# Optimization experiments

Measured on AMD Instinct MI355X. Metric: run time of the kernel, lower is better.

## Reference

```python
"""One inference step of a hybrid diffusion / flow-matching backbone (DEPTH = 4 interleaved layers).

Layer i uses token mixer (i mod 3): 0 = bidirectional S5 diagonal SSM (+GLU),
1 = chunked gMLP spatial gating, 2 = short gated convolution. Each mixer is followed
by a squared-ReLU MLP. Every sub-layer is pre-RMSNorm with adaLN shift/scale/gate from
SiLU(cond) through a per-layer linear map. Latent tokens are modulated by c (per request)
and context tokens by the learned c_ctx. Context tokens read only context tokens. Latent
S5 scans start from the final context scan state of the same direction. Conv and chunk-MLP
mixers treat context and latent as separate sequences.

Inputs:
  x_prompt      (BATCH, SEQ, D_MODEL)            context tokens of new requests (group i)
  x_sample      (DEC_BATCH, DEC_SEQ, D_MODEL)    noisy latent grid tokens (group ii)
  state_ssm_re  (DEC_BATCH, N_SSM_LAYERS, 2, SSM_GROUPS, SSM_STATE)  cached final context
  state_ssm_im  (same)                            S5 states (real / imag), dir 0 = fwd, 1 = bwd
  c             (DEC_BATCH, D_MODEL)             conditioning vectors of group (ii)
  c_ctx         (D_MODEL,)                       learned context modulation vector
  ... weights.
Outputs (tuple):
  y_prompt      (BATCH, SEQ, D_MODEL)
  y_sample      (DEC_BATCH, DEC_SEQ, D_MODEL)
  new_state_re  (BATCH, N_SSM_LAYERS, 2, SSM_GROUPS, SSM_STATE)
  new_state_im  (BATCH, N_SSM_LAYERS, 2, SSM_GROUPS, SSM_STATE)
"""
import math
import jax, jax.numpy as jnp
from jax import lax

D_MODEL = 1024
BATCH = 32
SEQ = 256
DEPTH = 4
DEC_BATCH = 4
DEC_SEQ = 1024

GRID_W = 64
N_MIXERS = 3
N_SSM_LAYERS = (DEPTH + 2) // 3
N_GMLP_LAYERS = (DEPTH + 1) // 3
N_CONV_LAYERS = DEPTH // 3

SSM_WIDTH = D_MODEL
SSM_GROUP = 16
SSM_GROUPS = SSM_WIDTH // SSM_GROUP
SSM_STATE = 64
N_DIR = 2
DT_MIN = 1e-3
DT_MAX = 1e-1

GMLP_WIDTH = 2 * D_MODEL
GMLP_CHUNK = 128
GMLP_GROUP_DIM = 128
GMLP_GROUPS = GMLP_WIDTH // GMLP_GROUP_DIM

CONV_WIDTH = 3
FFN_HIDDEN = 4 * D_MODEL
N_MOD = 6
EPS = 1e-6


def rms_norm(x, g):
    xf = x.astype(jnp.float32)
    y = xf * lax.rsqrt(jnp.mean(xf * xf, axis=-1, keepdims=True) + EPS)
    return (y * g.astype(jnp.float32)).astype(x.dtype)


def layer_norm_plain(x):
    xf = x.astype(jnp.float32)
    mu = jnp.mean(xf, axis=-1, keepdims=True)
    xc = xf - mu
    return (xc * lax.rsqrt(jnp.mean(xc * xc, axis=-1, keepdims=True) + EPS)).astype(x.dtype)


def adaln(cond, w, b):
    m = jax.nn.silu(cond) @ w + b
    return jnp.split(m[:, None, :], N_MOD, axis=-1)


def modulate(h, shift, scale):
    return h * (1.0 + scale) + shift


def grid_pos_embed(n_tokens):
    rows = n_tokens // GRID_W
    t = jnp.arange(rows * GRID_W)
    r = (t // GRID_W).astype(jnp.float32)
    col = (t % GRID_W).astype(jnp.float32)
    quarter = D_MODEL // 4
    freq = 1.0 / (10000.0 ** (jnp.arange(quarter, dtype=jnp.float32) / quarter))
    ar = r[:, None] * freq
    ac = col[:, None] * freq
    return jnp.concatenate([jnp.sin(ar), jnp.cos(ar), jnp.sin(ac), jnp.cos(ac)], axis=-1)


def cmul(ar, ai, br, bi):
    return ar * br - ai * bi, ar * bi + ai * br


def _scan_combine(e1, e2):
    a1r, a1i, b1r, b1i = e1
    a2r, a2i, b2r, b2i = e2
    ar, ai = cmul(a2r, a2i, a1r, a1i)
    br, bi = cmul(a2r, a2i, b1r, b1i)
    return ar, ai, br + b2r, bi + b2i


def zoh(lam_re, lam_im, log_dt, b_re, b_im):
    dt = jnp.exp(log_dt.astype(jnp.float32))[..., None]
    lr = lam_re.astype(jnp.float32)
    li = lam_im.astype(jnp.float32)
    mag = jnp.exp(lr * dt)
    ab_re = mag * jnp.cos(li * dt)
    ab_im = mag * jnp.sin(li * dt)
    den = lr * lr + li * li
    nr, ni = cmul(ab_re - 1.0, ab_im, lr, -li)
    f_re, f_im = nr / den, ni / den
    bb_re, bb_im = cmul(f_re[..., None], f_im[..., None], b_re.astype(jnp.float32), b_im.astype(jnp.float32))
    return ab_re, ab_im, bb_re, bb_im


def ssm_mixer(h, w_in, lam_re, lam_im, log_dt, b_re, b_im, c_re, c_im, d_skip, w_out, h0_re, h0_im):
    """Bidirectional S5 over positions. h (B,L,D). h0 (B,2,G,N) or None (zero start).
    Returns output (B,L,D) and per-direction state sequences (B,L,G,N) re/im."""
    bsz, length, _ = h.shape
    u = (h @ w_in).astype(jnp.float32)
    ug = u.reshape(bsz, length, SSM_GROUPS, SSM_GROUP)
    ab_re, ab_im, bb_re, bb_im = zoh(lam_re, lam_im, log_dt, b_re, b_im)
    bu_re = jnp.einsum('blgp,kgnp->kblgn', ug, bb_re)
    bu_im = jnp.einsum('blgp,kgnp->kblgn', ug, bb_im)
    y = d_skip.astype(jnp.float32) * u
    states = []
    for k, rev in ((0, False), (1, True)):
        a_re = jnp.broadcast_to(ab_re[k][None, None], bu_re[k].shape)
        a_im = jnp.broadcast_to(ab_im[k][None, None], bu_im[k].shape)
        acr, aci, sr, si = lax.associative_scan(_scan_combine, (a_re, a_im, bu_re[k], bu_im[k]), reverse=rev, axis=1)
        if h0_re is not None:
            pr, pim = cmul(acr, aci, h0_re[:, k][:, None].astype(jnp.float32), h0_im[:, k][:, None].astype(jnp.float32))
            sr, si = sr + pr, si + pim
        yk = (jnp.einsum('blgn,gpn->blgp', sr, c_re[k].astype(jnp.float32))
              - jnp.einsum('blgn,gpn->blgp', si, c_im[k].astype(jnp.float32)))
        y = y + yk.reshape(bsz, length, SSM_WIDTH)
        states.append((sr, si))
    z = jax.nn.gelu(y.astype(h.dtype))
    a, g = jnp.split(z @ w_out, 2, axis=-1)
    return a * jax.nn.sigmoid(g), states[0], states[1]


def gmlp_mixer(h, w_in, w_s, b_s, w_out):
    bsz, length, _ = h.shape
    z = jax.nn.gelu(h @ w_in)
    u, v = jnp.split(z, 2, axis=-1)
    v = layer_norm_plain(v)
    vc = v.reshape(bsz, length // GMLP_CHUNK, GMLP_CHUNK, GMLP_GROUPS, GMLP_GROUP_DIM)
    s = jnp.einsum('gpq,bcqgd->bcpgd', w_s, vc) + b_s.T[None, None, :, :, None]
    return (u * s.reshape(bsz, length, GMLP_WIDTH)) @ w_out


def conv_mixer(h, w_in, conv_w, w_out):
    gb, gc, xh = jnp.split(h @ w_in, 3, axis=-1)
    y = lax.conv_general_dilated(gc * xh, conv_w[:, None, :], window_strides=(1,),
                                 padding=((CONV_WIDTH // 2, CONV_WIDTH // 2),),
                                 dimension_numbers=('NWC', 'WIO', 'NWC'),
                                 feature_group_count=D_MODEL)
    return (gb * y) @ w_out


def sqrelu_ffn(h, w1, w2):
    return jnp.square(jax.nn.relu(h @ w1)) @ w2


def setup_inputs(seed: int = 0) -> dict:
    key = jax.random.key(seed)
    ks = jax.random.split(key, 32)
    f32 = jnp.float32

    def nrm(k, shape, scale):
        return jax.random.normal(k, shape, f32) * scale

    n_idx = jnp.arange(SSM_STATE, dtype=f32)
    ssm_shape = (N_SSM_LAYERS, N_DIR, SSM_GROUPS, SSM_STATE)
    return {
        "x_prompt": nrm(ks[0], (BATCH, SEQ, D_MODEL), 1.0),
        "x_sample": nrm(ks[1], (DEC_BATCH, DEC_SEQ, D_MODEL), 1.0),
        "state_ssm_re": nrm(ks[2], (DEC_BATCH, N_SSM_LAYERS, N_DIR, SSM_GROUPS, SSM_STATE), 0.05),
        "state_ssm_im": nrm(ks[3], (DEC_BATCH, N_SSM_LAYERS, N_DIR, SSM_GROUPS, SSM_STATE), 0.05),
        "c": nrm(ks[4], (DEC_BATCH, D_MODEL), 1.0),
        "c_ctx": nrm(ks[5], (D_MODEL,), 1.0),
        "w_mod": nrm(ks[6], (DEPTH, D_MODEL, N_MOD * D_MODEL), 0.5 * D_MODEL ** -0.5),
        "b_mod": nrm(ks[7], (DEPTH, N_MOD * D_MODEL), 0.01),
        "g_mix": 1.0 + nrm(ks[8], (DEPTH, D_MODEL), 0.02),
        "g_ffn": 1.0 + nrm(ks[9], (DEPTH, D_MODEL), 0.02),
        "ffn_w1": nrm(ks[10], (DEPTH, D_MODEL, FFN_HIDDEN), D_MODEL ** -0.5),
        "ffn_w2": nrm(ks[11], (DEPTH, FFN_HIDDEN, D_MODEL), FFN_HIDDEN ** -0.5),
        "ssm_w_in": nrm(ks[12], (N_SSM_LAYERS, D_MODEL, SSM_WIDTH), D_MODEL ** -0.5),
        "ssm_lam_re": -0.5 + nrm(ks[13], ssm_shape, 0.01),
        "ssm_lam_im": math.pi * n_idx + nrm(ks[14], ssm_shape, 0.01),
        "ssm_log_dt": jax.random.uniform(ks[15], (N_SSM_LAYERS, N_DIR, SSM_GROUPS), f32,
                                         minval=math.log(DT_MIN), maxval=math.log(DT_MAX)),
        "ssm_b_re": nrm(ks[16], ssm_shape + (SSM_GROUP,), (2.0 * SSM_GROUP) ** -0.5),
        "ssm_b_im": nrm(ks[17], ssm_shape + (SSM_GROUP,), (2.0 * SSM_GROUP) ** -0.5),
        "ssm_c_re": nrm(ks[18], (N_SSM_LAYERS, N_DIR, SSM_GROUPS, SSM_GROUP, SSM_STATE), (2.0 * SSM_STATE) ** -0.5),
        "ssm_c_im": nrm(ks[19], (N_SSM_LAYERS, N_DIR, SSM_GROUPS, SSM_GROUP, SSM_STATE), (2.0 * SSM_STATE) ** -0.5),
        "ssm_d": nrm(ks[20], (N_SSM_LAYERS, SSM_WIDTH), 1.0),
        "ssm_w_out": nrm(ks[21], (N_SSM_LAYERS, SSM_WIDTH, 2 * D_MODEL), SSM_WIDTH ** -0.5),
        "gmlp_w_in": nrm(ks[22], (N_GMLP_LAYERS, D_MODEL, 2 * GMLP_WIDTH), D_MODEL ** -0.5),
        "gmlp_w_s": nrm(ks[23], (N_GMLP_LAYERS, GMLP_GROUPS, GMLP_CHUNK, GMLP_CHUNK), GMLP_CHUNK ** -0.5),
        "gmlp_b_s": 1.0 + nrm(ks[24], (N_GMLP_LAYERS, GMLP_GROUPS, GMLP_CHUNK), 0.02),
        "gmlp_w_out": nrm(ks[25], (N_GMLP_LAYERS, GMLP_WIDTH, D_MODEL), GMLP_WIDTH ** -0.5),
        "conv_w_in": nrm(ks[26], (N_CONV_LAYERS, D_MODEL, 3 * D_MODEL), D_MODEL ** -0.5),
        "conv_w": nrm(ks[27], (N_CONV_LAYERS, CONV_WIDTH, D_MODEL), CONV_WIDTH ** -0.5),
        "conv_w_out": nrm(ks[28], (N_CONV_LAYERS, D_MODEL, D_MODEL), D_MODEL ** -0.5),
        "g_final": 1.0 + nrm(ks[29], (D_MODEL,), 0.02),
    }


def reference(x_prompt, x_sample, state_ssm_re, state_ssm_im, c, c_ctx, w_mod, b_mod, g_mix, g_ffn,
              ffn_w1, ffn_w2, ssm_w_in, ssm_lam_re, ssm_lam_im, ssm_log_dt, ssm_b_re, ssm_b_im,
              ssm_c_re, ssm_c_im, ssm_d, ssm_w_out, gmlp_w_in, gmlp_w_s, gmlp_b_s, gmlp_w_out,
              conv_w_in, conv_w, conv_w_out, g_final):
    xp = x_prompt
    n_lat = x_sample.shape[1]
    xs = x_sample + grid_pos_embed(n_lat).astype(x_sample.dtype)[None]
    cond_p = c_ctx[None, :]
    new_re, new_im = [], []
    for i in range(DEPTH):
        kind, j = i % N_MIXERS, i // N_MIXERS
        mp = adaln(cond_p, w_mod[i], b_mod[i])
        ms = adaln(c, w_mod[i], b_mod[i])
        hp = modulate(rms_norm(xp, g_mix[i]), mp[0], mp[1])
        hs = modulate(rms_norm(xs, g_mix[i]), ms[0], ms[1])
        if kind == 0:
            sp = (ssm_w_in[j], ssm_lam_re[j], ssm_lam_im[j], ssm_log_dt[j], ssm_b_re[j], ssm_b_im[j],
                  ssm_c_re[j], ssm_c_im[j], ssm_d[j], ssm_w_out[j])
            op, (fr, fi), (br, bi) = ssm_mixer(hp, *sp, None, None)
            os_, _, _ = ssm_mixer(hs, *sp, state_ssm_re[:, j], state_ssm_im[:, j])
            new_re.append(jnp.stack([fr[:, -1], br[:, 0]], axis=1))
            new_im.append(jnp.stack([fi[:, -1], bi[:, 0]], axis=1))
        elif kind == 1:
            op = gmlp_mixer(hp, gmlp_w_in[j], gmlp_w_s[j], gmlp_b_s[j], gmlp_w_out[j])
            os_ = gmlp_mixer(hs, gmlp_w_in[j], gmlp_w_s[j], gmlp_b_s[j], gmlp_w_out[j])
        else:
            op = conv_mixer(hp, conv_w_in[j], conv_w[j], conv_w_out[j])
            os_ = conv_mixer(hs, conv_w_in[j], conv_w[j], conv_w_out[j])
        xp = xp + mp[2] * op.astype(xp.dtype)
        xs = xs + ms[2] * os_.astype(xs.dtype)
        xp = xp + mp[5] * sqrelu_ffn(modulate(rms_norm(xp, g_ffn[i]), mp[3], mp[4]), ffn_w1[i], ffn_w2[i])
        xs = xs + ms[5] * sqrelu_ffn(modulate(rms_norm(xs, g_ffn[i]), ms[3], ms[4]), ffn_w1[i], ffn_w2[i])
    y_prompt = rms_norm(xp, g_final)
    y_sample = rms_norm(xs, g_final)
    return (y_prompt, y_sample, jnp.stack(new_re, axis=1), jnp.stack(new_im, axis=1))
```

## Files before the change

### kernel.hip

```cpp
#include <hip/hip_runtime.h>
#include <cstdio>
#include <cstdint>
#include <hip/hip_cooperative_groups.h>
namespace mk {
namespace cg = cooperative_groups;
#define LAS __attribute__((address_space(3)))
#define GAS __attribute__((address_space(1)))
typedef unsigned short bf16_t;
typedef short bf16x8 __attribute__((ext_vector_type(8)));
typedef short s16x4 __attribute__((ext_vector_type(4)));
typedef float f32x4 __attribute__((ext_vector_type(4)));
typedef float f32x2 __attribute__((ext_vector_type(2)));
typedef unsigned u32x4 __attribute__((ext_vector_type(4)));
typedef unsigned u32x2 __attribute__((ext_vector_type(2)));

constexpr int D = 1024, M = 12288, MP = 8192, FF = 4096, NCH = 768;
constexpr float EPS = 1e-6f;
constexpr int BM = 256, BK = 64, HALF = 128, HTB = HALF * BK * 2, STAGE_BYTES = 8 * HTB, NXCD = 8, WGM = 8;

typedef __bf16 bf16x2_t __attribute__((ext_vector_type(2)));
__device__ __forceinline__ unsigned cvt_pk_bf16(float lo, float hi) { const f32x2 v = {lo, hi}; const bf16x2_t b = __builtin_convertvector(v, bf16x2_t); return __builtin_bit_cast(unsigned, b); }
__device__ __forceinline__ unsigned f2bf(float f) { unsigned u = __builtin_bit_cast(unsigned, f); return (u + 0x7fffu + ((u >> 16) & 1u)) >> 16; }
__device__ __forceinline__ float bf_lo(unsigned w) { return __uint_as_float(w << 16); }
__device__ __forceinline__ float bf_hi(unsigned w) { return __uint_as_float(w & 0xffff0000u); }
__device__ __forceinline__ float rcp_f(float x) { return __builtin_amdgcn_rcpf(x); }
__device__ __forceinline__ float rsq_f(float x) { return __builtin_amdgcn_rsqf(x); }
__device__ __forceinline__ float gelu_tanh(float x) {
    const float t = x * x * (0.044715f * -2.0f * 0.7978845608028654f * 1.4426950408889634f) + (-2.0f * 0.7978845608028654f * 1.4426950408889634f);
    return x * rcp_f(1.0f + __builtin_amdgcn_exp2f(x * t));
}
__device__ __forceinline__ float sigmoid_f(float x) { return rcp_f(1.0f + __builtin_amdgcn_exp2f(x * -1.4426950408889634f)); }
__device__ __forceinline__ int cond_of_pm(int pm) { return pm < 32 ? 0 : 1 + ((pm - 32) >> 2); }
__device__ __forceinline__ int cond_of_row(int row) { return row < MP ? 0 : 1 + ((row - MP) >> 10); }

__host__ __device__ __forceinline__ int lds_byte(int r, int c) { const int st = (r >> 4) * 2 + (c >> 5), rr = r & 15, cc = c & 31, ob = rr * 64 + cc * 2; return st * 1024 + (ob ^ (((ob >> 9) & 1) << 5)); }
__host__ __device__ __forceinline__ void stage_rc(int b, int& R, int& C) { const int st = b / 1024, sb = b % 1024, swz = sb ^ (((sb >> 9) & 1) << 5); R = (st >> 1) * 16 + swz / 64; C = (st & 1) * 32 + (swz % 64) / 2; }
__host__ __device__ __forceinline__ int perm32(int rho) { const int n = rho >> 4, i = rho & 15; return 8 * (i >> 2) + 4 * n + (i & 3); }

struct Unit { int pm, pn; };
struct Gemm { const GAS char* A; const GAS char* Bt; int K; int lda; int ldb; size_t kstepA, hstepA, tstepA; };
struct ARowMajor { static __device__ __forceinline__ unsigned voff(int R, int C, int lda) { return (unsigned)(R * lda + C) * 2u; } };
struct AGroupChunk { static __device__ __forceinline__ unsigned voff(int R, int C, int) { return (unsigned)((((C >> 4) * NCH + (R >> 4)) * 256) + (R & 15) * 16 + (C & 15)) * 2u; } };
__device__ inline Gemm gemm_rowmajor(const GAS void* A, int lda, const GAS void* Bt, int ldb, int K) {
    Gemm g; g.A = (const GAS char*)A; g.Bt = (const GAS char*)Bt; g.K = K; g.lda = lda; g.ldb = ldb; g.kstepA = BK * 2; g.hstepA = (size_t)HALF * lda * 2; g.tstepA = 2 * g.hstepA; return g; }
__device__ inline Gemm gemm_groupchunk(const GAS void* A, const GAS void* Bt, int ldb, int K) {
    Gemm g; g.A = (const GAS char*)A; g.Bt = (const GAS char*)Bt; g.K = K; g.lda = 0; g.ldb = ldb; g.kstepA = (size_t)4 * NCH * 256 * 2; g.hstepA = 8 * 256 * 2; g.tstepA = 16 * 256 * 2; return g; }

struct StaticOrder {
    int nM, nN, nwg, G, c;
    __host__ __device__ void init(int M_, int N_, int G_, int c_) { nM = M_ / BM; nN = N_ / BM; nwg = nM * nN; G = G_; c = c_; }
    __host__ __device__ bool next(int i, Unit& u) const {
        const long L = (long)i * G + c; if (L >= nwg) return false;
        int wgid = (int)L; { const int q = nwg / NXCD, r = nwg % NXCD, xcd = wgid % NXCD, off = wgid / NXCD; wgid = (xcd < r ? xcd * (q + 1) : r * (q + 1) + (xcd - r) * q) + off; }
        const int nig = WGM * nN, gid = wgid / nig, fm = gid * WGM, gsz = (nM - fm) < WGM ? (nM - fm) : WGM;
        u.pm = fm + ((wgid % nig) % gsz); u.pn = (wgid % nig) / gsz; return true;
    }
};
struct SsmOrder {
    int G, c;
    __host__ __device__ bool next(int i, Unit& u) const { const int L = i * G + c; if (L >= 192) return false; u.pm = L; u.pn = L / 3; return true; }
};

template <class Epi, class AL, class Sched>
__device__ __forceinline__ void gemm_phase(LAS unsigned char* lds, const Gemm g, const Sched& S, const Epi& E) {
    int tid = threadIdx.x; asm volatile("" : "+v"(tid));
    const int wid = __builtin_amdgcn_readfirstlane(tid >> 6), lane = tid & 63, wr = wid >> 2, wc = wid & 3, fr = lane & 15, fq = lane >> 4;
    const int K = g.K, nt = K / BK;
    unsigned voffA[2], voffB[2];
#pragma unroll
    for (int i = 0; i < 2; ++i) { int R, C; stage_rc(tid * 16 + i * 8192, R, C); const int Rb = Epi::PERM ? ((R & ~31) + perm32(R & 31)) : R;
        voffA[i] = AL::voff(R, C, g.lda); voffB[i] = (unsigned)(Rb * g.ldb + C) * 2u; }
    const size_t kstepA = g.kstepA, hstepA = g.hstepA, tstepA = g.tstepA;
    const size_t kstepB = (size_t)(BK * 2), hstepB = (size_t)HALF * g.ldb * 2, tstepB = 2 * hstepB;
    const unsigned ldsw = (unsigned)wid * 1024u;
    const int aoff = lds_byte(wr * 64 + fr, fq * 8), boff = lds_byte(wc * 32 + fr, fq * 8);
#define PG8_SA(b, h) (((b) * 2 + (h)) * HTB)
#define PG8_SB(b, h) ((4 + (b) * 2 + (h)) * HTB)
#define PG8_STAGE(bufoff, gbase, voff) do { _Pragma("unroll") for (int _i = 0; _i < 2; ++_i) \
        __builtin_amdgcn_global_load_lds((const GAS unsigned*)((const GAS char*)(gbase) + (voff)[_i]), (LAS unsigned*)(lds + (bufoff) + ldsw + _i * 8192), 16, 0, 0); } while (0)
#define PG8_LDA(dst, b, h) do { _Pragma("unroll") for (int m = 0; m < 4; ++m) _Pragma("unroll") for (int k = 0; k < 2; ++k) dst[m][k] = *(const LAS bf16x8*)(lds + PG8_SA(b, h) + aoff + m * 2048 + k * 1024); } while (0)
#define PG8_LDB(dst, b, h) do { _Pragma("unroll") for (int n = 0; n < 2; ++n) _Pragma("unroll") for (int k = 0; k < 2; ++k) dst[n][k] = *(const LAS bf16x8*)(lds + PG8_SB(b, h) + boff + n * 2048 + k * 1024); } while (0)
#define PG8_MMA(ai, bj, At, Bt) do { __builtin_amdgcn_s_setprio(1); _Pragma("unroll") for (int m = 0; m < 4; ++m) _Pragma("unroll") for (int n = 0; n < 2; ++n) _Pragma("unroll") for (int k = 0; k < 2; ++k) \
        acc[ai][bj][m][n] = __builtin_amdgcn_mfma_f32_16x16x32_bf16(Bt[n][k], At[m][k], acc[ai][bj][m][n], 0, 0, 0); __builtin_amdgcn_s_setprio(0); } while (0)
#define PG8_WAIT_V(n) asm volatile("s_waitcnt vmcnt(" #n ")" ::: "memory")
#define PG8_WAIT_L(n) asm volatile("s_waitcnt lgkmcnt(" #n ")" ::: "memory")
#define PG8_BAR __builtin_amdgcn_s_barrier()
#define PG8_SCHED __builtin_amdgcn_sched_barrier(0)
    Unit cur, nxt; int ui = 0;
    if (!S.next(0, cur)) return;
    f32x4 acc[2][2][4][2];
#pragma unroll
    for (int a = 0; a < 2; ++a)
#pragma unroll
        for (int b = 0; b < 2; ++b)
#pragma unroll
            for (int m = 0; m < 4; ++m)
#pragma unroll
                for (int n = 0; n < 2; ++n) acc[a][b][m][n] = (f32x4){0.f, 0.f, 0.f, 0.f};
    bf16x8 At[4][2], B0[2][2], B1[2][2];
    const GAS char* cA = g.A + (size_t)cur.pm * tstepA; const GAS char* cB = g.Bt + (size_t)cur.pn * tstepB;
    PG8_STAGE(PG8_SB(0, 0), cB, voffB); PG8_STAGE(PG8_SB(0, 1), cB + hstepB, voffB); PG8_STAGE(PG8_SA(0, 0), cA, voffA); PG8_STAGE(PG8_SA(0, 1), cA + hstepA, voffA);
    if (wr == 1) PG8_BAR;
    PG8_WAIT_V(2); PG8_BAR;
    PG8_STAGE(PG8_SB(1, 0), cB + kstepB, voffB); PG8_STAGE(PG8_SA(1, 0), cA + kstepA, voffA); PG8_STAGE(PG8_SB(1, 1), cB + hstepB + kstepB, voffB);
    PG8_WAIT_V(6); PG8_BAR;
    for (;;) {
        const bool has_next = S.next(ui + 1, nxt);
        const GAS char* nA = has_next ? g.A + (size_t)nxt.pm * tstepA : cA; const GAS char* nB = has_next ? g.Bt + (size_t)nxt.pn * tstepB : cB;
        for (int t = 0; t < nt; t += 2) {
            const bool last = (t == nt - 2);
            const GAS char* a1 = cA + (size_t)(t + 1) * kstepA;
            const GAS char* a2 = last ? nA : cA + (size_t)(t + 2) * kstepA; const GAS char* b2 = last ? nB : cB + (size_t)(t + 2) * kstepB;
            const GAS char* a3 = a2 + kstepA; const GAS char* b3 = b2 + kstepB;
            PG8_LDB(B0, 0, 0); PG8_LDB(B1, 0, 1); PG8_SCHED; PG8_LDA(At, 0, 0); PG8_STAGE(PG8_SA(1, 1), a1 + hstepA, voffA);
            PG8_WAIT_V(8); PG8_WAIT_L(0); PG8_BAR; PG8_MMA(0, 0, At, B0); PG8_MMA(0, 1, At, B1); PG8_BAR; PG8_SCHED;
            PG8_LDA(At, 0, 1); PG8_STAGE(PG8_SB(0, 0), b2, voffB); PG8_STAGE(PG8_SB(0, 1), b2 + hstepB, voffB); PG8_STAGE(PG8_SA(0, 0), a2, voffA);
            PG8_WAIT_V(8); PG8_WAIT_L(0); PG8_BAR; PG8_MMA(1, 0, At, B0); PG8_MMA(1, 1, At, B1); PG8_BAR; PG8_SCHED;
            PG8_LDB(B0, 1, 0); PG8_LDB(B1, 1, 1); PG8_SCHED; PG8_LDA(At, 1, 0); PG8_STAGE(PG8_SA(0, 1), a2 + hstepA, voffA);
            PG8_WAIT_V(8); PG8_WAIT_L(0); PG8_BAR; PG8_MMA(0, 0, At, B0); PG8_MMA(0, 1, At, B1); PG8_BAR; PG8_SCHED;
            PG8_LDA(At, 1, 1); PG8_STAGE(PG8_SB(1, 0), b3, voffB); PG8_STAGE(PG8_SB(1, 1), b3 + hstepB, voffB); PG8_STAGE(PG8_SA(1, 0), a3, voffA);
            PG8_WAIT_V(8); PG8_WAIT_L(0); PG8_BAR; PG8_MMA(1, 0, At, B0); PG8_MMA(1, 1, At, B1); PG8_BAR; PG8_SCHED;
        }
        if (wr == 0) PG8_BAR;
        if constexpr (!Epi::AFTER_DRAIN) E(acc, cur, wr, wc, fr, fq);
        if (!has_next) break;
#pragma unroll
        for (int a = 0; a < 2; ++a)
#pragma unroll
            for (int b = 0; b < 2; ++b)
#pragma unroll
                for (int m = 0; m < 4; ++m)
#pragma unroll
                    for (int n = 0; n < 2; ++n) acc[a][b][m][n] = (f32x4){0.f, 0.f, 0.f, 0.f};
        cur = nxt; cA = nA; cB = nB; ++ui;
        if (wr == 1) PG8_BAR;
    }
    PG8_WAIT_V(0);
    PG8_BAR;
    if constexpr (Epi::AFTER_DRAIN) E.fused(acc, cur, wr, wc, fr, fq, lds, tid);
#undef PG8_SA
#undef PG8_SB
#undef PG8_STAGE
#undef PG8_LDA
#undef PG8_LDB
#undef PG8_MMA
#undef PG8_WAIT_V
#undef PG8_WAIT_L
#undef PG8_BAR
#undef PG8_SCHED
}

typedef const f32x4 (&AccRef)[2][2][4][2];

__device__ __forceinline__ void load_rstd(const GAS float* rowss, int ns, int row0, int fq, float (&rs)[2][4]) {
    f32x4 a[2][4];
#pragma unroll
    for (int ai = 0; ai < 2; ++ai)
#pragma unroll
        for (int m = 0; m < 4; ++m) { const GAS f32x4* p = (const GAS f32x4*)(rowss + (size_t)(row0 + ai * HALF + m * 16) * 32) + fq; a[ai][m] = p[0] + p[4]; }
#pragma unroll
    for (int ai = 0; ai < 2; ++ai)
#pragma unroll
        for (int m = 0; m < 4; ++m) { float t = (a[ai][m][0] + a[ai][m][1]) + (a[ai][m][2] + a[ai][m][3]); t += __shfl_xor(t, 16); t += __shfl_xor(t, 32);
            rs[ai][m] = rsq_f(t * (1.0f / D) + EPS); }
}

template <int ACT> struct EpiIn {
    static constexpr bool PERM = true, AFTER_DRAIN = false;
    GAS bf16_t* O; int ldc; const GAS float* rowss; int ns; const GAS float* sw; int swld; GAS float* vstat;
    __device__ __forceinline__ void operator()(AccRef acc, const Unit& u, int wr, int wc, int fr, int fq) const {
        const int row0 = u.pm * BM + wr * 64 + fr, col0 = u.pn * BM + wc * 32 + 8 * fq;
        float rs[2][4]; load_rstd(rowss, ns, row0, fq, rs);
        const GAS float* swp = sw + (unsigned)(cond_of_pm(u.pm) * swld + col0);
        const bool stats = ACT == 2 && u.pn >= 8;
#pragma unroll
        for (int bj = 0; bj < 2; ++bj) {
            const f32x4 b0 = *(const GAS f32x4*)(swp + bj * HALF), b1 = *(const GAS f32x4*)(swp + bj * HALF + 4);
#pragma unroll
            for (int ai = 0; ai < 2; ++ai)
#pragma unroll
                for (int m = 0; m < 4; ++m) {
                    const unsigned r = (unsigned)(row0 + ai * HALF + m * 16);
                    f32x4 v0 = acc[ai][bj][m][0] * rs[ai][m] + b0, v1 = acc[ai][bj][m][1] * rs[ai][m] + b1;
                    if (ACT == 1) {
#pragma unroll
                        for (int j = 0; j < 4; ++j) { const float a = fmaxf(v0[j], 0.f), b = fmaxf(v1[j], 0.f); v0[j] = a * a; v1[j] = b * b; } }
                    if (ACT == 2) {
#pragma unroll
                        for (int j = 0; j < 4; ++j) { v0[j] = gelu_tanh(v0[j]); v1[j] = gelu_tanh(v1[j]); } }
                    u32x4 w; w.x = cvt_pk_bf16(v0[0], v0[1]); w.y = cvt_pk_bf16(v0[2], v0[3]); w.z = cvt_pk_bf16(v1[0], v1[1]); w.w = cvt_pk_bf16(v1[2], v1[3]);
                    *(GAS u32x4*)(O + (r * (unsigned)ldc + (unsigned)(col0 + bj * HALF))) = w;
                    if (ACT == 2) { if (stats) {
                        float a = (v0[0] + v0[1]) + (v0[2] + v0[3]) + (v1[0] + v1[1]) + (v1[2] + v1[3]);
                        float b = (v0[0] * v0[0] + v0[1] * v0[1]) + (v0[2] * v0[2] + v0[3] * v0[3]) + (v1[0] * v1[0] + v1[1] * v1[1]) + (v1[2] * v1[2] + v1[3] * v1[3]);
                        a += __shfl_xor(a, 16); a += __shfl_xor(a, 32); b += __shfl_xor(b, 16); b += __shfl_xor(b, 32);
                        if (fq == 0) *(GAS f32x2*)(vstat + (r * 64u + (unsigned)(((u.pn - 8) * 2 + bj) * 4 + wc)) * 2u) = (f32x2){a, b}; } }
                }
        }
    }
};
struct EpiU {
    static constexpr bool PERM = true, AFTER_DRAIN = false;
    GAS bf16_t* UgS; const GAS float* rowss; const GAS float* sw;
    __device__ __forceinline__ void operator()(AccRef acc, const Unit& u, int wr, int wc, int fr, int fq) const {
        const int row0 = u.pm * BM + wr * 64 + fr, col0 = u.pn * BM + wc * 32 + 8 * fq;
        float rs[2][4]; load_rstd(rowss, 16, row0, fq, rs);
        const GAS float* swp = sw + (size_t)cond_of_pm(u.pm) * 1024 + col0;
#pragma unroll
        for (int bj = 0; bj < 2; ++bj) {
            const f32x4 b0 = *(const GAS f32x4*)(swp + bj * HALF), b1 = *(const GAS f32x4*)(swp + bj * HALF + 4);
            const int g = (col0 + bj * HALF) >> 4, p0 = (col0 & 15);
#pragma unroll
            for (int ai = 0; ai < 2; ++ai)
#pragma unroll
                for (int m = 0; m < 4; ++m) {
                    const f32x4 v0 = acc[ai][bj][m][0] * rs[ai][m] + b0, v1 = acc[ai][bj][m][1] * rs[ai][m] + b1;
                    u32x4 w; w.x = cvt_pk_bf16(v0[0], v0[1]); w.y = cvt_pk_bf16(v0[2], v0[3]); w.z = cvt_pk_bf16(v1[0], v1[1]); w.w = cvt_pk_bf16(v1[2], v1[3]);
                    const int chunk = u.pm * 16 + ai * 8 + wr * 4 + m;
                    *(GAS u32x4*)(UgS + ((size_t)g * NCH + chunk) * 512 + fr * 16 + p0) = w;
                }
        }
    }
};
struct EpiScan {
    static constexpr bool PERM = true, AFTER_DRAIN = true;
    GAS bf16_t* UgS; const GAS float* lamT; const GAS float* h0_re; const GAS float* h0_im; GAS float* new_re; GAS float* new_im; int j;
    static __device__ __forceinline__ int lidx(int row, int col) { return row * 128 + ((((col >> 2) ^ row) & 31) << 2) + (col & 3); }
    __device__ __forceinline__ void fused(AccRef acc, const Unit& u, int wr, int wc, int fr, int fq, LAS unsigned char* lds, int tid) const {
        LAS float* T = (LAS float*)lds;
        const int g = u.pn, mt = u.pm - 3 * g, n = tid & 63, slot = __builtin_amdgcn_readfirstlane(tid >> 6);
        const int len = mt < 2 ? 16 : 64, nsq = mt < 2 ? 2 : (slot < 4 ? 1 : 0), sl0 = mt < 2 ? slot * 2 : slot;
#pragma unroll 1
        for (int k = 0; k < 2; ++k) {
#pragma unroll
            for (int ai = 0; ai < 2; ++ai)
#pragma unroll
                for (int m = 0; m < 4; ++m) { const int row = ai * HALF + wr * 64 + m * 16 + fr;
#pragma unroll
                    for (int nn = 0; nn < 2; ++nn) { const int col = wc * 32 + 8 * fq + 4 * nn; *(LAS f32x4*)(T + lidx(row, col)) = k == 0 ? acc[ai][0][m][nn] : acc[ai][1][m][nn]; } }
            __syncthreads();
            const float lr = lamT[(((unsigned)j * 64 + g) * 2 + k) * 128 + 2 * n], li = lamT[(((unsigned)j * 64 + g) * 2 + k) * 128 + 2 * n + 1];
            for (int q = 0; q < nsq; ++q) {
                const int sl = sl0 + q, r0 = sl * len;
                float sr = 0.f, si = 0.f;
                if (mt == 2) { const unsigned o = ((((unsigned)sl * 2 + j) * 2 + k) * 64 + g) * 64 + n; sr = h0_re[o]; si = h0_im[o]; }
                GAS bf16_t* so = UgS + ((size_t)g * NCH + mt * 256) * 512 + 256 + k * 128 + n;
                for (int i = 0; i < len; ++i) {
                    const int row = k == 0 ? r0 + i : r0 + len - 1 - i;
                    so[(unsigned)row * 512u] = (bf16_t)f2bf(sr); so[(unsigned)row * 512u + 64u] = (bf16_t)f2bf(si);
                    const float ar = T[lidx(row, n)], ai2 = T[lidx(row, 64 + n)];
                    const float nr = lr * sr - li * si + ar, ni = lr * si + li * sr + ai2; sr = nr; si = ni;
                }
                if (mt < 2) { const unsigned o = ((((unsigned)(mt * 16 + sl) * 2 + j) * 2 + k) * 64 + g) * 64 + n; new_re[o] = sr; new_im[o] = si; }
            }
            __syncthreads();
        }
    }
};
struct EpiY {
    static constexpr bool PERM = true, AFTER_DRAIN = false;
    GAS bf16_t* Zg;
    __device__ __forceinline__ void operator()(AccRef acc, const Unit& u, int wr, int wc, int fr, int fq) const {
        const int row0 = u.pm * BM + wr * 64 + fr, col0 = wc * 32 + 8 * fq;
#pragma unroll
        for (int ai = 0; ai < 2; ++ai)
#pragma unroll
            for (int m = 0; m < 4; ++m) { GAS bf16_t* rp = Zg + (size_t)(row0 + ai * HALF + m * 16) * 256 + col0;
#pragma unroll
                for (int bj = 0; bj < 2; ++bj) { const f32x4 v0 = acc[ai][bj][m][0], v1 = acc[ai][bj][m][1];
                    u32x4 w; w.x = cvt_pk_bf16(gelu_tanh(v0[0]), gelu_tanh(v0[1])); w.y = cvt_pk_bf16(gelu_tanh(v0[2]), gelu_tanh(v0[3]));
                    w.z = cvt_pk_bf16(gelu_tanh(v1[0]), gelu_tanh(v1[1])); w.w = cvt_pk_bf16(gelu_tanh(v1[2]), gelu_tanh(v1[3]));
                    *(GAS u32x4*)(rp + bj * HALF) = w; } }
    }
};
template <bool GATED> struct EpiRes {
    static constexpr bool PERM = true, AFTER_DRAIN = false;
    GAS float* X; GAS bf16_t* XN; const GAS float* gate; const GAS float* gsn; GAS float* rowss_next;
    __device__ __forceinline__ void operator()(AccRef acc, const Unit& u, int wr, int wc, int fr, int fq) const {
        constexpr int NB = GATED ? 1 : 2;
        const int row0 = u.pm * BM + wr * 64 + fr, col0 = u.pn * (GATED ? HALF : BM) + wc * 32 + 8 * fq;
        const int ci = cond_of_pm(u.pm);
#pragma unroll
        for (int bj = 0; bj < NB; ++bj) {
            const int col = col0 + bj * HALF;
            const f32x4 g0 = *(const GAS f32x4*)(gate + (size_t)ci * 6144 + col), g1 = *(const GAS f32x4*)(gate + (size_t)ci * 6144 + col + 4);
            f32x4 n0 = {0.f, 0.f, 0.f, 0.f}, n1 = n0;
            if (gsn) { n0 = *(const GAS f32x4*)(gsn + ci * 1024 + col); n1 = *(const GAS f32x4*)(gsn + ci * 1024 + col + 4); }
#pragma unroll
            for (int ai = 0; ai < 2; ++ai) {
                f32x4 xv[4][2];
#pragma unroll
                for (int m = 0; m < 4; ++m) { const GAS float* xp = X + (size_t)(row0 + ai * HALF + m * 16) * D + col; xv[m][0] = *(const GAS f32x4*)xp; xv[m][1] = *(const GAS f32x4*)(xp + 4); }
#pragma unroll
                for (int m = 0; m < 4; ++m) {
                    GAS float* xp = X + (size_t)(row0 + ai * HALF + m * 16) * D + col;
                    f32x4 v0 = acc[ai][bj][m][0], v1 = acc[ai][bj][m][1];
                    if (GATED) { const f32x4 q0 = acc[ai][1][m][0], q1 = acc[ai][1][m][1];
#pragma unroll
                        for (int j = 0; j < 4; ++j) { v0[j] *= sigmoid_f(q0[j]); v1[j] *= sigmoid_f(q1[j]); } }
                    const f32x4 x0 = xv[m][0] + g0 * v0, x1 = xv[m][1] + g1 * v1;
                    *(GAS f32x4*)xp = x0; *(GAS f32x4*)(xp + 4) = x1;
                    if (gsn) {
                        float a = (x0[0] * x0[0] + x0[1] * x0[1]) + (x0[2] * x0[2] + x0[3] * x0[3]) + (x1[0] * x1[0] + x1[1] * x1[1]) + (x1[2] * x1[2] + x1[3] * x1[3]);
                        const f32x4 y0 = x0 * n0, y1 = x1 * n1;
                        u32x4 w; w.x = cvt_pk_bf16(y0[0], y0[1]); w.y = cvt_pk_bf16(y0[2], y0[3]); w.z = cvt_pk_bf16(y1[0], y1[1]); w.w = cvt_pk_bf16(y1[2], y1[3]);
                        *(GAS u32x4*)(XN + (size_t)(row0 + ai * HALF + m * 16) * D + col) = w;
                        a += __shfl_xor(a, 16); a += __shfl_xor(a, 32);
                        if (fq == 0) rowss_next[(size_t)(row0 + ai * HALF + m * 16) * 32 + (GATED ? u.pn * 4 + wc : (u.pn * 2 + bj) * 4 + wc)] = a;
                    }
                }
            }
        }
    }
};

#define XB_TMO      128
#define XB_XCNT(j)  (256  + 64 * (j))
#define XB_XSUB(j)  (1280 + 64 * (j))
#define XB_XGEN(j)  (2304 + 64 * (j))
#define XB_TOP      3328
#define XB_TOPGEN   3392
#define XCD_BAR_WORDS 3456
#define XB_SPIN_CAP (1u << 18)
__device__ __forceinline__ unsigned xb_ld(GAS unsigned* p)              { return __hip_atomic_load(p, __ATOMIC_RELAXED, __HIP_MEMORY_SCOPE_AGENT); }
__device__ __forceinline__ unsigned xb_add(GAS unsigned* p, unsigned v) { return __hip_atomic_fetch_add(p, v, __ATOMIC_RELAXED, __HIP_MEMORY_SCOPE_AGENT); }
__device__ __forceinline__ unsigned xb_xcc_id() { return (unsigned)__builtin_amdgcn_s_getreg((3 << 11) | 20) & 0xFu; }
#define XB_SPIN(cond, bar) do { unsigned _sp = 0; while (cond) { __builtin_amdgcn_s_sleep(1); \
    if ((++_sp & 255u) == 0u) { if (xb_ld(&(bar)[XB_TMO])) break; if (_sp > XB_SPIN_CAP) { (void)xb_add(&(bar)[XB_TMO], 1u); break; } } } } while (0)
struct XcdBarrier { GAS unsigned* bar; unsigned x; volatile LAS unsigned* st; };
__device__ __forceinline__ XcdBarrier xcd_barrier_post(GAS unsigned* bar, volatile LAS unsigned* st) {
    XcdBarrier b; b.bar = bar; b.x = xb_xcc_id(); b.st = st;
    if (threadIdx.x == 0) (void)xb_add(&bar[XB_XCNT(b.x)], 1u);
    return b;
}
__device__ __forceinline__ void xcd_barrier_complete(GAS unsigned* bar, unsigned x, unsigned& nloc, unsigned& nx) {
    const unsigned G = gridDim.x * gridDim.y * gridDim.z;
    unsigned sum, cnt, mine, sp = 0u;
    for (;;) {
        sum = 0u; cnt = 0u;
#pragma unroll 1
        for (unsigned j = 0; j < 16; ++j) { const unsigned c = xb_ld(&bar[XB_XCNT(j)]); sum += c; cnt += (c > 0u) ? 1u : 0u; }
        mine = xb_ld(&bar[XB_XCNT(x)]);
        if (sum == G) break;
        __builtin_amdgcn_s_sleep(1);
        if ((++sp & 255u) == 0u) { if (xb_ld(&bar[XB_TMO])) break; if (sp > XB_SPIN_CAP) { (void)xb_add(&bar[XB_TMO], 1u); break; } }
    }
    nloc = mine > 0u ? mine : 1u; nx = cnt > 0u ? cnt : 1u;
}
__device__ __forceinline__ void xcd_barrier(const XcdBarrier& b) {
    asm volatile("s_waitcnt vmcnt(0)" ::: "memory");
    __syncthreads();
    if (threadIdx.x == 0) {
        GAS unsigned* bar = b.bar; unsigned bx_ = b.x;
        asm volatile("" : "+s"(bar), "+s"(bx_));
        __builtin_amdgcn_s_waitcnt(0);
        unsigned nloc = b.st[0], nx = b.st[1];
        if (nloc == 0u) { xcd_barrier_complete(bar, bx_, nloc, nx); b.st[0] = nloc; b.st[1] = nx; }
        const unsigned old = xb_add(&bar[XB_XSUB(bx_)], 1u);
        const unsigned gen = old / nloc;
        if (old + 1u == (gen + 1u) * nloc) {
            __builtin_amdgcn_fence(__ATOMIC_RELEASE, "agent");
            asm volatile("s_waitcnt vmcnt(0)" ::: "memory");
            const unsigned og = xb_add(&bar[XB_TOP], 1u);
            const unsigned tg = og / nx;
            if (og + 1u == (tg + 1u) * nx) xb_add(&bar[XB_TOPGEN], 1u);
            else XB_SPIN(xb_ld(&bar[XB_TOPGEN]) == tg, bar);
            __builtin_amdgcn_fence(__ATOMIC_ACQUIRE, "agent");
            xb_add(&bar[XB_XGEN(bx_)], 1u);
            asm volatile("s_waitcnt vmcnt(0)" ::: "memory");
        } else {
            XB_SPIN(xb_ld(&bar[XB_XGEN(bx_)]) == gen, bar);
            __builtin_amdgcn_fence(__ATOMIC_ACQUIRE, "agent");
            asm volatile("s_waitcnt vmcnt(0)" ::: "memory");
        }
    }
    __syncthreads();
}

constexpr size_t MiB = 1u << 20;
constexpr size_t WS_CTL = 0, CTL_BYTES = 2 * MiB;
constexpr int CW_BAR = 4096;
constexpr size_t WS_TAB = 2 * MiB;
constexpr size_t TAB_GSA = WS_TAB, TAB_GSB = TAB_GSA + 4 * 5 * 1024 * 4, TAB_SWA = TAB_GSB + 4 * 5 * 1024 * 4, TAB_SWB = TAB_SWA + 4 * 5 * 4096 * 4, TAB_LAMT = TAB_SWB + 4 * 5 * 4096 * 4;
static_assert(TAB_LAMT + 2 * 64 * 2 * 64 * 2 * 4 <= 4 * MiB, "tables");
constexpr size_t WS_W1 = 4 * MiB, WS_W2 = 36 * MiB, WS_SWIN = 68 * MiB, WS_SWOUT = 72 * MiB, WS_GWIN = 80 * MiB, WS_GWOUT = 88 * MiB, WS_GWS = 92 * MiB,
                 WS_CWIN = 93 * MiB, WS_CWOUT = 99 * MiB, WS_BTY = 101 * MiB, WS_BTS = 133 * MiB;
constexpr size_t WS_XN = 149 * MiB;
constexpr size_t WS_R = 173 * MiB;
constexpr size_t WS_R2 = 269 * MiB;
constexpr size_t WS_ROWSS = 317 * MiB;
constexpr size_t WS_VSTAT = 329 * MiB;
constexpr size_t WS_MODS = 335 * MiB;
constexpr size_t WS_END = 336 * MiB;

constexpr int LDS_BYTES = 147456;
constexpr int MISC_OFF = STAGE_BYTES;

struct Args { const float* in[30]; float* out; unsigned char* ws; int ph_lo, ph_hi; };

__device__ __forceinline__ unsigned pk2(float lo, float hi) { return f2bf(lo) | (f2bf(hi) << 16); }
__device__ __forceinline__ float wave_sum(float v) {
#pragma unroll
    for (int o = 1; o < 64; o <<= 1) v += __shfl_xor(v, o);
    return v;
}
template <int MAP> __device__ __forceinline__ int rowmap(int n) {
    if (MAP == 1) { const int half = n >> 10, c = n & 1023; return (c >> 7) * 256 + half * 128 + (c & 127); }
    return n;
}
template <int MAP> __device__ __forceinline__ void transpose_item(const GAS float* W, int K, int N, GAS bf16_t* WT, LAS float* scr, int item, int lane) {
    const int nblk = N / 32, kb = item / nblk, nb = item % nblk, k0 = 64 * kb, n0 = 32 * nb;
    float wv[32];
#pragma unroll
    for (int i = 0; i < 32; ++i) wv[i] = W[(size_t)(k0 + 2 * i + (lane >> 5)) * N + n0 + (lane & 31)];
#pragma unroll
    for (int i = 0; i < 32; ++i) scr[(2 * i + (lane >> 5)) * 33 + (lane & 31)] = wv[i];
    asm volatile("s_waitcnt lgkmcnt(0)" ::: "memory");
    const int c = lane & 7;
#pragma unroll
    for (int j = 0; j < 4; ++j) { const int n = (lane >> 3) + 8 * j; const LAS float* s = scr + (8 * c) * 33 + n;
        u32x4 o; o.x = pk2(s[0 * 33], s[1 * 33]); o.y = pk2(s[2 * 33], s[3 * 33]); o.z = pk2(s[4 * 33], s[5 * 33]); o.w = pk2(s[6 * 33], s[7 * 33]);
        *(GAS u32x4*)(WT + (size_t)rowmap<MAP>(n0 + n) * K + k0 + 8 * c) = o; }
    asm volatile("s_waitcnt lgkmcnt(0)" ::: "memory");
}

__device__ __forceinline__ void ssm_build(const Args& a, int j, int g, LAS unsigned char* lds, GAS unsigned char* ws) {
    const int tid = threadIdx.x;
    LAS float* PR = (LAS float*)lds;
    LAS float* PI = PR + 2 * 17 * 64;
    LAS float* BR = PI + 2 * 17 * 64;
    LAS float* BI = BR + 2 * 64 * 16;
    LAS float* CR = BI + 2 * 64 * 16;
    LAS float* CI = CR + 2 * 16 * 64;
    LAS float* WR = CI + 2 * 16 * 64;
    LAS float* WI = WR + 2 * 64 * 16;
    LAS float* KT = WI + 2 * 64 * 16;
    const GAS float* lam_re = ((const GAS float*)a.in[13]); const GAS float* lam_im = ((const GAS float*)a.in[14]); const GAS float* log_dt = ((const GAS float*)a.in[15]);
    const GAS float* b_re = ((const GAS float*)a.in[16]); const GAS float* b_im = ((const GAS float*)a.in[17]); const GAS float* c_re = ((const GAS float*)a.in[18]); const GAS float* c_im = ((const GAS float*)a.in[19]); const GAS float* dsk = ((const GAS float*)a.in[20]);
    __syncthreads();
    if (tid < 128) {
        const int k = tid >> 6, n = tid & 63, pidx = (j * 2 + k) * 64 + g;
        const float dt = expf(log_dt[pidx]);
        const float lr = lam_re[pidx * 64 + n], li = lam_im[pidx * 64 + n];
        for (int e = 0; e <= 16; ++e) { const float mag = expf((float)e * lr * dt); float sn, cs; sincosf((float)e * (li * dt), &sn, &cs); PR[(k * 17 + e) * 64 + n] = mag * cs; PI[(k * 17 + e) * 64 + n] = mag * sn; }
        const float mag = expf(lr * dt); const float abr = mag * cosf(li * dt), abi = mag * sinf(li * dt);
        const float den = lr * lr + li * li;
        const float nr = (abr - 1.0f) * lr + abi * li, ni = -(abr - 1.0f) * li + abi * lr;
        const float fr = nr / den, fi = ni / den;
        for (int p = 0; p < 16; ++p) { const float br = b_re[((size_t)pidx * 64 + n) * 16 + p], bi = b_im[((size_t)pidx * 64 + n) * 16 + p];
            BR[(k * 64 + n) * 16 + p] = fr * br - fi * bi; BI[(k * 64 + n) * 16 + p] = fr * bi + fi * br; }
        GAS float* lamT = (GAS float*)(ws + TAB_LAMT) + (((size_t)j * 64 + g) * 2 + k) * 128;
        lamT[2 * n] = PR[(k * 17 + 16) * 64 + n]; lamT[2 * n + 1] = PI[(k * 17 + 16) * 64 + n];
    }
    for (int i = tid; i < 2048; i += 512) { const int k = i >> 10, r = i & 1023; const size_t o = ((size_t)(j * 2 + k) * 64 + g) * 1024 + r; CR[i] = c_re[o]; CI[i] = c_im[o]; }
    __syncthreads();
    {
        const int k = tid >> 8, po = (tid >> 4) & 15, pi = tid & 15;
        for (int e = 0; e < 16; ++e) {
            for (int i = tid; i < 2048; i += 512) { const int kk = i >> 10, n = (i >> 4) & 63; const float pr = PR[(kk * 17 + e) * 64 + n], pim = PI[(kk * 17 + e) * 64 + n];
                WR[i] = pr * BR[i] - pim * BI[i]; WI[i] = pr * BI[i] + pim * BR[i]; }
            __syncthreads();
            float s = 0.f;
#pragma unroll 8
            for (int n = 0; n < 64; ++n) s += CR[(k * 16 + po) * 64 + n] * WR[(k * 64 + n) * 16 + pi] - CI[(k * 16 + po) * 64 + n] * WI[(k * 64 + n) * 16 + pi];
            KT[((k * 16 + e) * 16 + po) * 16 + pi] = s;
            __syncthreads();
        }
    }
    GAS bf16_t* BtY = (GAS bf16_t*)(ws + WS_BTY) + ((size_t)j * 64 + g) * 256 * 512;
    GAS bf16_t* BtS = (GAS bf16_t*)(ws + WS_BTS) + ((size_t)j * 64 + g) * 256 * 256;
    for (int pc = tid; pc < 256 * 32; pc += 512) {
        const int row = pc >> 5, kc = (pc & 31) * 8, t = row >> 4, po = row & 15, s = kc >> 4, pi0 = kc & 15;
        float v[8];
#pragma unroll
        for (int q = 0; q < 8; ++q) { const int pi = pi0 + q; float x = 0.f;
            if (s <= t) x += KT[((0 * 16 + (t - s)) * 16 + po) * 16 + pi];
            if (s >= t) x += KT[((1 * 16 + (s - t)) * 16 + po) * 16 + pi];
            if (s == t && pi == po) x += dsk[j * 1024 + g * 16 + po];
            v[q] = x; }
        u32x4 o; o.x = pk2(v[0], v[1]); o.y = pk2(v[2], v[3]); o.z = pk2(v[4], v[5]); o.w = pk2(v[6], v[7]);
        *(GAS u32x4*)(BtY + (size_t)row * 512 + kc) = o;
    }
    for (int pc = tid; pc < 256 * 32; pc += 512) {
        const int row = pc >> 5, kc = (pc & 31) * 8, t = row >> 4, po = row & 15, k = kc >> 7, ri = (kc >> 6) & 1, n0 = kc & 63;
        const int e = k == 0 ? t + 1 : 16 - t;
        float v[8];
#pragma unroll
        for (int q = 0; q < 8; ++q) { const int n = n0 + q; const float cr = CR[(k * 16 + po) * 64 + n], cim = CI[(k * 16 + po) * 64 + n], pr = PR[(k * 17 + e) * 64 + n], pim = PI[(k * 17 + e) * 64 + n];
            v[q] = ri == 0 ? (cr * pr - cim * pim) : -(cr * pim + cim * pr); }
        u32x4 o; o.x = pk2(v[0], v[1]); o.y = pk2(v[2], v[3]); o.z = pk2(v[4], v[5]); o.w = pk2(v[6], v[7]);
        *(GAS u32x4*)(BtY + (size_t)row * 512 + 256 + kc) = o;
    }
    for (int pc = tid; pc < 256 * 32; pc += 512) {
        const int row = pc >> 5, kc = (pc & 31) * 8, k = row >> 7, ri = (row >> 6) & 1, n = row & 63, s = kc >> 4, pi0 = kc & 15;
        const int e = k == 0 ? 15 - s : s;
        const float pr = PR[(k * 17 + e) * 64 + n], pim = PI[(k * 17 + e) * 64 + n];
        float v[8];
#pragma unroll
        for (int q = 0; q < 8; ++q) { const float br = BR[(k * 64 + n) * 16 + pi0 + q], bi = BI[(k * 64 + n) * 16 + pi0 + q]; v[q] = ri == 0 ? (pr * br - pim * bi) : (pr * bi + pim * br); }
        u32x4 o; o.x = pk2(v[0], v[1]); o.y = pk2(v[2], v[3]); o.z = pk2(v[4], v[5]); o.w = pk2(v[6], v[7]);
        *(GAS u32x4*)(BtS + (size_t)row * 256 + kc) = o;
    }
    __syncthreads();
}

__device__ __forceinline__ void mods_task(const Args& a, GAS float* mods, LAS unsigned char* lds, int task, int tid) {
    const int cg = task % 48, l = task / 48, wave = tid >> 6, lane = tid & 63, half = lane >> 5, c4 = lane & 31;
    const GAS float* c = ((const GAS float*)a.in[4]); const GAS float* c_ctx = ((const GAS float*)a.in[5]); const GAS float* w_mod = ((const GAS float*)a.in[6]); const GAS float* b_mod = ((const GAS float*)a.in[7]);
    LAS float* sil = (LAS float*)lds;
    LAS float* red = sil + 5 * 1024;
    __syncthreads();
    for (int i = tid; i < 5 * 1024; i += 512) { const int ci = i >> 10, k = i & 1023; const float v = ci == 0 ? c_ctx[k] : c[(ci - 1) * 1024 + k]; sil[i] = v / (1.0f + expf(-v)); }
    __syncthreads();
    const GAS float* w = w_mod + ((size_t)l * 1024 + wave * 128 + half) * 6144 + cg * 128 + c4 * 4;
    f32x4 acc[5];
#pragma unroll
    for (int ci = 0; ci < 5; ++ci) acc[ci] = (f32x4){0.f, 0.f, 0.f, 0.f};
#pragma unroll 1
    for (int b = 0; b < 2; ++b) {
        f32x4 wv[32];
#pragma unroll
        for (int i = 0; i < 32; ++i) wv[i] = *(const GAS f32x4*)(w + (size_t)(b * 64 + 2 * i) * 6144);
#pragma unroll
        for (int i = 0; i < 32; ++i) { const int k = wave * 128 + b * 64 + 2 * i + half;
#pragma unroll
            for (int ci = 0; ci < 5; ++ci) acc[ci] += wv[i] * sil[ci * 1024 + k]; }
    }
#pragma unroll
    for (int ci = 0; ci < 5; ++ci) {
#pragma unroll
        for (int q = 0; q < 4; ++q) acc[ci][q] += __shfl_xor(acc[ci][q], 32);
        if (half == 0) *(LAS f32x4*)(red + (wave * 5 + ci) * 128 + c4 * 4) = acc[ci]; }
    __syncthreads();
    for (int i = tid; i < 5 * 128; i += 512) { const int ci = i >> 7, cc = i & 127; float t = 0.f;
#pragma unroll
        for (int wv2 = 0; wv2 < 8; ++wv2) t += red[(wv2 * 5 + ci) * 128 + cc];
        mods[((size_t)l * 5 + ci) * 6144 + cg * 128 + cc] = t + b_mod[l * 6144 + cg * 128 + cc]; }
}

__device__ __forceinline__ void xinit_row(const Args& a, GAS float* X, int row, int lane) {
    GAS f32x4* o = (GAS f32x4*)(X + (size_t)row * D) + lane;
    if (row < MP) { const GAS f32x4* s = (const GAS f32x4*)(((const GAS float*)a.in[0]) + (size_t)row * D) + lane;
#pragma unroll
        for (int q = 0; q < 4; ++q) o[64 * q] = s[64 * q];
        return; }
    const GAS f32x4* s = (const GAS f32x4*)(((const GAS float*)a.in[1]) + (size_t)(row - MP) * D) + lane;
    const int t = (row - MP) & 1023; const float rr = (float)(t >> 6), cc = (float)(t & 63);
    float freq[4];
#pragma unroll
    for (int e = 0; e < 4; ++e) freq[e] = expf(-(float)(4 * lane + e) * (9.210340371976184f / 256.0f));
    f32x4 v[4];
#pragma unroll
    for (int q = 0; q < 4; ++q) v[q] = s[64 * q];
#pragma unroll
    for (int e = 0; e < 4; ++e) { float sr, cr, sc, cc2; sincosf(rr * freq[e], &sr, &cr); sincosf(cc * freq[e], &sc, &cc2); v[0][e] += sr; v[1][e] += cr; v[2][e] += sc; v[3][e] += cc2; }
#pragma unroll
    for (int q = 0; q < 4; ++q) o[64 * q] = v[q];
}


__device__ __forceinline__ void sw_job(const GAS float* mods, int l, int sidx, const GAS bf16_t* WT, int N, GAS float* dst, int dld, int wv, int nw, int lane) {
    float sh[5][16];
#pragma unroll
    for (int ci = 0; ci < 5; ++ci) { const GAS float* sp = mods + ((size_t)l * 5 + ci) * 6144 + sidx * 1024 + lane * 16;
#pragma unroll
        for (int q = 0; q < 4; ++q) { const f32x4 v = *(const GAS f32x4*)(sp + 4 * q); sh[ci][4 * q] = v[0]; sh[ci][4 * q + 1] = v[1]; sh[ci][4 * q + 2] = v[2]; sh[ci][4 * q + 3] = v[3]; } }
    for (int r = wv * 8; r < N; r += nw * 8) {
        u32x4 w0[8], w1[8];
#pragma unroll
        for (int nn = 0; nn < 8; ++nn) { w0[nn] = *(const GAS u32x4*)(WT + (size_t)(r + nn) * D + lane * 16); w1[nn] = *(const GAS u32x4*)(WT + (size_t)(r + nn) * D + lane * 16 + 8); }
#pragma unroll
        for (int nn = 0; nn < 8; ++nn) {
            const float wf[16] = {bf_lo(w0[nn].x), bf_hi(w0[nn].x), bf_lo(w0[nn].y), bf_hi(w0[nn].y), bf_lo(w0[nn].z), bf_hi(w0[nn].z), bf_lo(w0[nn].w), bf_hi(w0[nn].w),
                                  bf_lo(w1[nn].x), bf_hi(w1[nn].x), bf_lo(w1[nn].y), bf_hi(w1[nn].y), bf_lo(w1[nn].z), bf_hi(w1[nn].z), bf_lo(w1[nn].w), bf_hi(w1[nn].w)};
#pragma unroll
            for (int ci = 0; ci < 5; ++ci) { float t = 0.f;
#pragma unroll
                for (int q = 0; q < 16; ++q) t += wf[q] * sh[ci][q];
                t = wave_sum(t);
                if (lane == 0) dst[ci * dld + r + nn] = t; }
        }
    }
}
__device__ __forceinline__ void sw_mix_job(GAS unsigned char* ws, const GAS float* mods, int l, int wv, int nw, int lane) {
    GAS float* swA = (GAS float*)(ws + TAB_SWA);
    if (l == 0) sw_job(mods, 0, 0, (const GAS bf16_t*)(ws + WS_SWIN), 1024, swA, 1024, wv, nw, lane);
    else if (l == 1) sw_job(mods, 1, 0, (const GAS bf16_t*)(ws + WS_GWIN), 4096, swA + 1 * 5 * 4096, 4096, wv, nw, lane);
    else if (l == 2) sw_job(mods, 2, 0, (const GAS bf16_t*)(ws + WS_CWIN), 3072, swA + 2 * 5 * 4096, 3072, wv, nw, lane);
    else sw_job(mods, 3, 0, (const GAS bf16_t*)(ws + WS_SWIN) + (size_t)D * D, 1024, swA + 3 * 5 * 4096, 1024, wv, nw, lane);
}
__device__ __forceinline__ void sw_ffn_job(GAS unsigned char* ws, const GAS float* mods, int l, int wv, int nw, int lane) {
    sw_job(mods, l, 3, (const GAS bf16_t*)(ws + WS_W1) + (size_t)l * D * FF, 4096, (GAS float*)(ws + TAB_SWB) + l * 5 * 4096, 4096, wv, nw, lane);
}

constexpr int NPH = 28;
#ifndef MK_ALLCG
#define MK_ALLCG 0
#endif
__global__ void __launch_bounds__(512, 2) fwd(Args args) {
    extern __shared__ __attribute__((aligned(16))) unsigned char lds_raw[];
    LAS unsigned char* lds = (LAS unsigned char*)lds_raw;
    volatile LAS unsigned* MISC = (volatile LAS unsigned*)(lds + MISC_OFF);
    const int tid = threadIdx.x, lane = tid & 63, wave = __builtin_amdgcn_readfirstlane(tid >> 6);
    const int G = gridDim.x, bx = blockIdx.x, vcu = (G % 8 == 0) ? (bx % 8) * (G / 8) + bx / 8 : bx;
    GAS unsigned* ctl = (GAS unsigned*)((GAS unsigned char*)args.ws + WS_CTL);
    for (int u = tid; u < 64; u += 512) MISC[u] = 0u;
    __syncthreads();
    XcdBarrier bar = xcd_barrier_post(ctl + CW_BAR, MISC + 8);
#ifdef MK_RANGE
    const int lo = args.ph_lo, hi = args.ph_hi;
#else
    constexpr int lo = 0, hi = 23;
#endif
    int ph = 0;
#define IN_PH (lo <= ph && ph < hi)
#define SEAM() do { if (IN_PH && ph + 1 < hi) { if (ph == 0 || MK_ALLCG) cg::this_grid().sync(); else xcd_barrier(bar); } ++ph; } while (0)

    const int gw = vcu * 8 + wave, NGW = G * 8;
#define PH_PTRS() GAS unsigned char* ws = (GAS unsigned char*)args.ws; asm volatile("" : "+s"(ws)); \
    int tid_o_ = threadIdx.x; asm volatile("" : "+v"(tid_o_)); const int tid = tid_o_, lane = tid_o_ & 63; (void)tid; (void)lane; \
    GAS float* X = (GAS float*)args.out; GAS bf16_t* XN = (GAS bf16_t*)(ws + WS_XN); GAS float* mods = (GAS float*)(ws + WS_MODS); \
    GAS float* gsA = (GAS float*)(ws + TAB_GSA); GAS float* gsB = (GAS float*)(ws + TAB_GSB); GAS float* swA = (GAS float*)(ws + TAB_SWA); GAS float* swB = (GAS float*)(ws + TAB_SWB); \
    GAS float* rowss = (GAS float*)(ws + WS_ROWSS); GAS float* vstat = (GAS float*)(ws + WS_VSTAT); \
    GAS bf16_t* Hb = (GAS bf16_t*)(ws + WS_R); GAS bf16_t* UgS = (GAS bf16_t*)(ws + WS_R); GAS float* Sloc = (GAS float*)(ws + WS_R + 48 * MiB); GAS bf16_t* Zg = (GAS bf16_t*)(ws + WS_R + 48 * MiB); GAS bf16_t* A2 = (GAS bf16_t*)(ws + WS_R2); \
    (void)X; (void)XN; (void)mods; (void)gsA; (void)gsB; (void)swA; (void)swB; (void)rowss; (void)vstat; (void)Hb; (void)UgS; (void)Sloc; (void)Zg; (void)A2;
#define PH_LAYER() const GAS float* rs_mix = rowss + (size_t)(2 * layer) * M * 32; GAS float* rs_ffn = rowss + (size_t)(2 * layer + 1) * M * 32; GAS float* rs_next = rowss + (size_t)((2 * layer + 2) & 7) * M * 32; \
    const GAS float* modl = mods + (size_t)layer * 5 * 6144; (void)rs_mix; (void)rs_ffn; (void)rs_next; (void)modl;

    if (IN_PH) { PH_PTRS();
        const bool ssm_blk = bx < 128 && G == 256;
        if (G == 256) { if (bx < 128) ssm_build(args, bx >> 6, bx & 63, lds, ws); else for (int t = bx - 128; t < 192; t += 128) mods_task(args, mods, lds, t, tid); }
        else { for (int t = bx; t < 128; t += G) ssm_build(args, t >> 6, t & 63, lds, ws); for (int t = bx; t < 192; t += G) mods_task(args, mods, lds, t, tid); }
        __syncthreads();
        LAS float* scr = (LAS float*)(lds + wave * 16384);
        constexpr int I_W1 = 2048, I_W2 = 2048, I_SI = 512, I_SO = 1024, I_GI = 2048, I_GO = 1024, I_CI = 1536, I_CO = 512;
        constexpr int NT = 4 * I_W1 + 4 * I_W2 + 2 * I_SI + 2 * I_SO + I_GI + I_GO + I_CI + I_CO;
        const int nvw = G == 256 ? 3072 : NGW;
        const int vid0 = G == 256 ? (ssm_blk ? bx * 8 + wave : 1024 + ((bx - 128) * 8 + wave) * 2) : bx * 8 + wave;
        for (int rep = 0; rep < ((G == 256 && !ssm_blk) ? 2 : 1); ++rep)
        for (int it = vid0 + rep; it < NT; it += nvw) {
            int r = it;
            if (r < 4 * I_W1) { const int l = r / I_W1; transpose_item<0>(((const GAS float*)args.in[10]) + (size_t)l * D * FF, D, FF, (GAS bf16_t*)(ws + WS_W1) + (size_t)l * D * FF, scr, r % I_W1, lane); continue; } r -= 4 * I_W1;
            if (r < 4 * I_W2) { const int l = r / I_W2; transpose_item<0>(((const GAS float*)args.in[11]) + (size_t)l * D * FF, FF, D, (GAS bf16_t*)(ws + WS_W2) + (size_t)l * D * FF, scr, r % I_W2, lane); continue; } r -= 4 * I_W2;
            if (r < 2 * I_SI) { const int l = r / I_SI; transpose_item<0>(((const GAS float*)args.in[12]) + (size_t)l * D * D, D, D, (GAS bf16_t*)(ws + WS_SWIN) + (size_t)l * D * D, scr, r % I_SI, lane); continue; } r -= 2 * I_SI;
            if (r < 2 * I_SO) { const int l = r / I_SO; transpose_item<1>(((const GAS float*)args.in[21]) + (size_t)l * D * 2048, D, 2048, (GAS bf16_t*)(ws + WS_SWOUT) + (size_t)l * D * 2048, scr, r % I_SO, lane); continue; } r -= 2 * I_SO;
            if (r < I_GI) { transpose_item<0>(((const GAS float*)args.in[22]), D, 4096, (GAS bf16_t*)(ws + WS_GWIN), scr, r, lane); continue; } r -= I_GI;
            if (r < I_GO) { transpose_item<0>(((const GAS float*)args.in[25]), 2048, D, (GAS bf16_t*)(ws + WS_GWOUT), scr, r, lane); continue; } r -= I_GO;
            if (r < I_CI) { transpose_item<0>(((const GAS float*)args.in[26]), D, 3072, (GAS bf16_t*)(ws + WS_CWIN), scr, r, lane); continue; } r -= I_CI;
            transpose_item<0>(((const GAS float*)args.in[28]), D, D, (GAS bf16_t*)(ws + WS_CWOUT), scr, r, lane);
        }
        {
            const GAS float* s = ((const GAS float*)args.in[23]); GAS bf16_t* d = (GAS bf16_t*)(ws + WS_GWS);
            for (int i = (gw * 64 + lane) * 8; i < 16 * 128 * 128; i += NGW * 64 * 8) { const f32x4 a0 = *(const GAS f32x4*)(s + i), a1 = *(const GAS f32x4*)(s + i + 4);
                u32x4 o; o.x = pk2(a0[0], a0[1]); o.y = pk2(a0[2], a0[3]); o.z = pk2(a1[0], a1[1]); o.w = pk2(a1[2], a1[3]); *(GAS u32x4*)(d + i) = o; }
        }
        for (int row = gw; row < M; row += NGW) xinit_row(args, X, row, lane);
    }
    SEAM();
    if (IN_PH) { PH_PTRS();
        for (int i = gw * 64 + lane; i < 4 * 5 * 1024; i += NGW * 64) { const int l = i / 5120, ci = (i / 1024) % 5, c = i & 1023;
            const GAS float* md = mods + ((size_t)l * 5 + ci) * 6144;
            gsA[i] = ((const GAS float*)args.in[8])[l * 1024 + c] * (1.0f + md[1024 + c]); gsB[i] = ((const GAS float*)args.in[9])[l * 1024 + c] * (1.0f + md[4 * 1024 + c]); }
        sw_mix_job(ws, mods, 0, gw, NGW, lane);
        for (int row = gw; row < M; row += 3 * NGW) {
            const GAS float* gm = ((const GAS float*)args.in[8]);
            f32x4 v[3][4];
#pragma unroll
            for (int rr = 0; rr < 3; ++rr)
#pragma unroll
                for (int q = 0; q < 4; ++q) v[rr][q] = ((const GAS f32x4*)(X + (size_t)(row + rr * NGW) * D) + lane)[64 * q];
#pragma unroll
            for (int rr = 0; rr < 3; ++rr) {
                const int r = row + rr * NGW, ci = cond_of_row(r); const GAS float* md = mods + ((size_t)0 * 5 + ci) * 6144;
                float t = 0.f;
#pragma unroll
                for (int q = 0; q < 4; ++q) t += (v[rr][q][0] * v[rr][q][0] + v[rr][q][1] * v[rr][q][1]) + (v[rr][q][2] * v[rr][q][2] + v[rr][q][3] * v[rr][q][3]);
                t = wave_sum(t);
                if (lane < 32) rowss[(size_t)r * 32 + lane] = lane == 0 ? t : 0.f;
                GAS u32x2* o = (GAS u32x2*)(XN + (size_t)r * D) + lane;
#pragma unroll
                for (int q = 0; q < 4; ++q) { const int c = 256 * q + 4 * lane; const f32x4 gg = *(const GAS f32x4*)(gm + c), sc = *(const GAS f32x4*)(md + 1024 + c);
                    const f32x4 y = v[rr][q] * gg * (sc + 1.0f); u32x2 w; w.x = cvt_pk_bf16(y[0], y[1]); w.y = cvt_pk_bf16(y[2], y[3]); o[64 * q] = w; }
            }
        }
    }
    SEAM();
#pragma unroll 1
    for (int layer = 0; layer < 4; ++layer) {
        const int kind = layer % 3, j = layer / 3;
        if (kind == 0) {
            if (IN_PH) { PH_PTRS(); PH_LAYER(); const Gemm g = gemm_rowmajor(XN, D, (const GAS bf16_t*)(ws + WS_SWIN) + (size_t)j * D * D, D, D); StaticOrder S; S.init(M, D, G, bx);
                EpiU E{UgS, rs_mix, swA + layer * 5 * 4096}; gemm_phase<EpiU, ARowMajor, StaticOrder>(lds, g, S, E);
                if (layer == 0 && bx >= 192) sw_ffn_job(ws, mods, 0, (bx - 192) * 8 + wave, (G - 192) * 8, lane); }
            SEAM();
            if (IN_PH) { PH_PTRS(); PH_LAYER(); SsmOrder S{G, bx};
                { const Gemm g = gemm_rowmajor(UgS, 512, (const GAS bf16_t*)(ws + WS_BTS) + (size_t)j * 64 * 256 * 256, 256, 256);
                  EpiScan E{UgS, (const GAS float*)(ws + TAB_LAMT), ((const GAS float*)args.in[2]), ((const GAS float*)args.in[3]), (GAS float*)args.out + (size_t)M * D, (GAS float*)args.out + (size_t)M * D + 32 * 2 * 2 * 64 * 64, j};
                  gemm_phase<EpiScan, ARowMajor, SsmOrder>(lds, g, S, E); }
                asm volatile("s_waitcnt vmcnt(0)" ::: "memory"); __syncthreads(); __builtin_amdgcn_fence(__ATOMIC_ACQUIRE, "agent"); asm volatile("s_waitcnt vmcnt(0)" ::: "memory"); __syncthreads();
                { const Gemm g = gemm_rowmajor(UgS, 512, (const GAS bf16_t*)(ws + WS_BTY) + (size_t)j * 64 * 256 * 512, 512, 512);
                  EpiY E{Zg}; gemm_phase<EpiY, ARowMajor, SsmOrder>(lds, g, S, E); } }
            SEAM();
            if (IN_PH) { PH_PTRS(); PH_LAYER(); const Gemm g = gemm_groupchunk(Zg, (const GAS bf16_t*)(ws + WS_SWOUT) + (size_t)j * D * 2048, D, D); StaticOrder S; S.init(M, 2048, G, bx);
                EpiRes<true> E{X, XN, modl + 2 * 1024, gsB + layer * 5 * 1024, rs_ffn}; gemm_phase<EpiRes<true>, AGroupChunk, StaticOrder>(lds, g, S, E); }
            SEAM();
        } else if (kind == 1) {
            if (IN_PH) { PH_PTRS(); PH_LAYER(); const Gemm g = gemm_rowmajor(XN, D, (const GAS bf16_t*)(ws + WS_GWIN), D, D); StaticOrder S; S.init(M, 4096, G, bx);
                EpiIn<2> E{Hb, 4096, rs_mix, 16, swA + layer * 5 * 4096, 4096, vstat}; gemm_phase<EpiIn<2>, ARowMajor, StaticOrder>(lds, g, S, E); }
            SEAM();
            if (IN_PH) { PH_PTRS(); PH_LAYER();
                const GAS bf16_t* Wsb = (const GAS bf16_t*)(ws + WS_GWS); const GAS float* b_s = ((const GAS float*)args.in[24]);
                constexpr int VST = 288;
                for (int unit = vcu; unit < 96 * 16; unit += G) {
                    const int c = unit >> 4, g = unit & 15, row0 = c * 128;
                    __syncthreads();
                    LAS f32x2* mr = (LAS f32x2*)(lds + 128 * VST);
                    if (tid < 128) { const GAS f32x4* p = (const GAS f32x4*)(vstat + (size_t)(row0 + tid) * 128); float s1 = 0.f, s2 = 0.f;
#pragma unroll
                        for (int q = 0; q < 32; ++q) { const f32x4 v = p[q]; s1 += v[0] + v[2]; s2 += v[1] + v[3]; }
                        const float mu = s1 * (1.0f / 2048.0f), var = s2 * (1.0f / 2048.0f) - mu * mu; mr[tid] = (f32x2){mu, rsq_f(fmaxf(var, 0.f) + EPS)}; }
                    __syncthreads();
#pragma unroll
                    for (int i = 0; i < 4; ++i) { const int pc = tid + 512 * i, q = pc >> 4, d8 = pc & 15;
                        const u32x4 w = *(const GAS u32x4*)(Hb + (size_t)(row0 + q) * 4096 + 2048 + g * 128 + d8 * 8);
                        const f32x2 st = mr[q]; const float mu = st[0], rstd = st[1];
                        u32x4 o; o.x = cvt_pk_bf16((bf_lo(w.x) - mu) * rstd, (bf_hi(w.x) - mu) * rstd); o.y = cvt_pk_bf16((bf_lo(w.y) - mu) * rstd, (bf_hi(w.y) - mu) * rstd);
                        o.z = cvt_pk_bf16((bf_lo(w.z) - mu) * rstd, (bf_hi(w.z) - mu) * rstd); o.w = cvt_pk_bf16((bf_lo(w.w) - mu) * rstd, (bf_hi(w.w) - mu) * rstd);
                        *(LAS u32x4*)(lds + q * VST + d8 * 16) = o; }
                    __syncthreads();
                    f32x4 acc[8];
#pragma unroll
                    for (int nt = 0; nt < 8; ++nt) acc[nt] = (f32x4){0.f, 0.f, 0.f, 0.f};
                    const int fr = lane & 15, fq = lane >> 4;
#pragma unroll
                    for (int kk = 0; kk < 4; ++kk) {
                        const bf16x8 wf = *(const GAS bf16x8*)(Wsb + ((size_t)g * 128 + wave * 16 + fr) * 128 + kk * 32 + fq * 8);
#pragma unroll
                        for (int nt = 0; nt < 8; ++nt) {
                            const LAS unsigned char* p0 = lds + (kk * 32 + fq * 8 + (fr >> 2)) * VST + (nt * 16 + 4 * (fr & 3)) * 2;
                            const s16x4 lo4 = __builtin_bit_cast(s16x4, __builtin_amdgcn_ds_read_tr16_b64_v4i16((LAS s16x4*)p0));
                            const s16x4 hi4 = __builtin_bit_cast(s16x4, __builtin_amdgcn_ds_read_tr16_b64_v4i16((LAS s16x4*)(p0 + 4 * VST)));
                            const bf16x8 vf = {lo4[0], lo4[1], lo4[2], lo4[3], hi4[0], hi4[1], hi4[2], hi4[3]};
                            acc[nt] = __builtin_amdgcn_mfma_f32_16x16x32_bf16(vf, wf, acc[nt], 0, 0, 0);
                        }
                    }
                    const int p = wave * 16 + fr, row = row0 + p; const float bs = b_s[g * 128 + p];
#pragma unroll
                    for (int nt = 0; nt < 8; ++nt) { const int ch = g * 128 + nt * 16 + 4 * fq;
                        const u32x2 uu = *(const GAS u32x2*)(Hb + (size_t)row * 4096 + ch);
                        u32x2 o; o.x = cvt_pk_bf16(bf_lo(uu.x) * (acc[nt][0] + bs), bf_hi(uu.x) * (acc[nt][1] + bs)); o.y = cvt_pk_bf16(bf_lo(uu.y) * (acc[nt][2] + bs), bf_hi(uu.y) * (acc[nt][3] + bs));
                        *(GAS u32x2*)(A2 + (size_t)row * 2048 + ch) = o; }
                }
                __syncthreads();
            }
            SEAM();
            if (IN_PH) { PH_PTRS(); PH_LAYER(); const Gemm g = gemm_rowmajor(A2, 2048, (const GAS bf16_t*)(ws + WS_GWOUT), 2048, 2048); StaticOrder S; S.init(M, D, G, bx);
                EpiRes<false> E{X, XN, modl + 2 * 1024, gsB + layer * 5 * 1024, rs_ffn}; gemm_phase<EpiRes<false>, ARowMajor, StaticOrder>(lds, g, S, E); }
            SEAM();
        } else {
            if (IN_PH) { PH_PTRS(); PH_LAYER(); const Gemm g = gemm_rowmajor(XN, D, (const GAS bf16_t*)(ws + WS_CWIN), D, D); StaticOrder S; S.init(M, 3072, G, bx);
                EpiIn<0> E{Hb, 3072, rs_mix, 16, swA + layer * 5 * 4096, 3072, nullptr}; gemm_phase<EpiIn<0>, ARowMajor, StaticOrder>(lds, g, S, E); }
            SEAM();
            if (IN_PH) { PH_PTRS(); PH_LAYER();
                const GAS float* cw = ((const GAS float*)args.in[27]);
                for (int it = gw * 64 + lane; it < M * 128; it += NGW * 64) {
                    const int row = it >> 7, c8 = (it & 127) * 8;
                    const int L = row < MP ? 256 : 1024, t = row < MP ? (row & 255) : ((row - MP) & 1023);
                    const GAS bf16_t* pr = Hb + (size_t)row * 3072 + c8;
                    float y[8];
#pragma unroll
                    for (int q = 0; q < 8; ++q) y[q] = 0.f;
#pragma unroll
                    for (int w = 0; w < 3; ++w) { const int tt = t + w - 1; if (tt < 0 || tt >= L) continue;
                        const u32x4 gc = *(const GAS u32x4*)(pr + (ptrdiff_t)(w - 1) * 3072 + 1024), xh = *(const GAS u32x4*)(pr + (ptrdiff_t)(w - 1) * 3072 + 2048);
                        const f32x4 k0 = *(const GAS f32x4*)(cw + w * 1024 + c8), k1 = *(const GAS f32x4*)(cw + w * 1024 + c8 + 4);
                        y[0] += k0[0] * bf_lo(gc.x) * bf_lo(xh.x); y[1] += k0[1] * bf_hi(gc.x) * bf_hi(xh.x); y[2] += k0[2] * bf_lo(gc.y) * bf_lo(xh.y); y[3] += k0[3] * bf_hi(gc.y) * bf_hi(xh.y);
                        y[4] += k1[0] * bf_lo(gc.z) * bf_lo(xh.z); y[5] += k1[1] * bf_hi(gc.z) * bf_hi(xh.z); y[6] += k1[2] * bf_lo(gc.w) * bf_lo(xh.w); y[7] += k1[3] * bf_hi(gc.w) * bf_hi(xh.w); }
                    const u32x4 gb = *(const GAS u32x4*)pr;
                    u32x4 o; o.x = cvt_pk_bf16(bf_lo(gb.x) * y[0], bf_hi(gb.x) * y[1]); o.y = cvt_pk_bf16(bf_lo(gb.y) * y[2], bf_hi(gb.y) * y[3]);
                    o.z = cvt_pk_bf16(bf_lo(gb.z) * y[4], bf_hi(gb.z) * y[5]); o.w = cvt_pk_bf16(bf_lo(gb.w) * y[6], bf_hi(gb.w) * y[7]);
                    *(GAS u32x4*)(A2 + (size_t)row * D + c8) = o;
                }
            }
            SEAM();
            if (IN_PH) { PH_PTRS(); PH_LAYER(); const Gemm g = gemm_rowmajor(A2, D, (const GAS bf16_t*)(ws + WS_CWOUT), D, D); StaticOrder S; S.init(M, D, G, bx);
                EpiRes<false> E{X, XN, modl + 2 * 1024, gsB + layer * 5 * 1024, rs_ffn}; gemm_phase<EpiRes<false>, ARowMajor, StaticOrder>(lds, g, S, E); }
            SEAM();
        }
        if (IN_PH) { PH_PTRS(); PH_LAYER(); const Gemm g = gemm_rowmajor(XN, D, (const GAS bf16_t*)(ws + WS_W1) + (size_t)layer * D * FF, D, D); StaticOrder S; S.init(M, FF, G, bx);
            EpiIn<1> E{Hb, FF, rs_ffn, kind == 0 ? 32 : 16, swB + layer * 5 * 4096, 4096, nullptr}; gemm_phase<EpiIn<1>, ARowMajor, StaticOrder>(lds, g, S, E); }
        SEAM();
        if (IN_PH) { PH_PTRS(); PH_LAYER(); const Gemm g = gemm_rowmajor(Hb, FF, (const GAS bf16_t*)(ws + WS_W2) + (size_t)layer * D * FF, FF, FF); StaticOrder S; S.init(M, D, G, bx);
            EpiRes<false> E{X, XN, modl + 5 * 1024, layer < 3 ? gsA + (layer + 1) * 5 * 1024 : nullptr, rs_next}; gemm_phase<EpiRes<false>, ARowMajor, StaticOrder>(lds, g, S, E);
            if (layer < 3 && bx >= 192) { sw_mix_job(ws, mods, layer + 1, (bx - 192) * 8 + wave, (G - 192) * 8, lane); sw_ffn_job(ws, mods, layer + 1, (bx - 192) * 8 + wave, (G - 192) * 8, lane); } }
        SEAM();
    }
    if (IN_PH) { PH_PTRS();
        const GAS float* gf = ((const GAS float*)args.in[29]);
        for (int row = gw; row < M; row += 3 * NGW) {
            f32x4 v[3][4];
#pragma unroll
            for (int rr = 0; rr < 3; ++rr)
#pragma unroll
                for (int q = 0; q < 4; ++q) v[rr][q] = ((const GAS f32x4*)(X + (size_t)(row + rr * NGW) * D) + lane)[64 * q];
            f32x4 gq[4];
#pragma unroll
            for (int q = 0; q < 4; ++q) gq[q] = *(const GAS f32x4*)(gf + 256 * q + 4 * lane);
#pragma unroll
            for (int rr = 0; rr < 3; ++rr) { float t = 0.f;
#pragma unroll
                for (int q = 0; q < 4; ++q) t += (v[rr][q][0] * v[rr][q][0] + v[rr][q][1] * v[rr][q][1]) + (v[rr][q][2] * v[rr][q][2] + v[rr][q][3] * v[rr][q][3]);
                t = wave_sum(t); const float r0 = rsq_f(t * (1.0f / D) + EPS);
                GAS f32x4* xr = (GAS f32x4*)(X + (size_t)(row + rr * NGW) * D) + lane;
#pragma unroll
                for (int q = 0; q < 4; ++q) xr[64 * q] = v[rr][q] * r0 * gq[q]; }
        }
    }
    ++ph;
#undef IN_PH
#undef SEAM
}

static bool launch(void* const* d_in, float* out, unsigned char* ws, int lo, int hi, hipStream_t stream) {
    static int grid = 0;
    if (grid == 0) {
        int dev = 0, cus = 0, per_cu = 0;
        if (hipGetDevice(&dev) != hipSuccess || hipDeviceGetAttribute(&cus, hipDeviceAttributeMultiprocessorCount, dev) != hipSuccess) { grid = -1; return false; }
        if (hipFuncSetAttribute((const void*)fwd, hipFuncAttributeMaxDynamicSharedMemorySize, LDS_BYTES) != hipSuccess) { fprintf(stderr, "hipFuncSetAttribute failed\n"); grid = -1; return false; }
        if (hipOccupancyMaxActiveBlocksPerMultiprocessor(&per_cu, (const void*)fwd, 512, LDS_BYTES) != hipSuccess || per_cu < 1) { fprintf(stderr, "occupancy query: %d\n", per_cu); (void)hipGetLastError(); per_cu = 1; }
        grid = cus;
    }
    if (grid < 0) return false;
    Args a{};
    for (int i = 0; i < 30; ++i) a.in[i] = (const float*)d_in[i];
    a.out = out; a.ws = ws; a.ph_lo = lo; a.ph_hi = hi;
    void* kargs[] = {&a};
    const hipError_t e = hipLaunchCooperativeKernel((const void*)fwd, dim3(grid), dim3(512), kargs, LDS_BYTES, stream);
    if (e != hipSuccess) { fprintf(stderr, "cooperative launch failed: %s (grid %d)\n", hipGetErrorString(e), grid); return false; }
    return true;
}
}
extern "C" void kernel_launch(void* const* d_in, const int* in_sizes, int n_in, void* d_out, int out_size, void* d_ws, size_t ws_size, hipStream_t stream) {
    if (n_in != 30 || ws_size < mk::WS_END) { fprintf(stderr, "kernel_launch: unexpected n_in %d / ws %zu\n", n_in, ws_size); return; }
    (void)hipMemsetAsync((char*)d_ws + mk::WS_CTL, 0, mk::CTL_BYTES, stream);
    mk::launch(d_in, (float*)d_out, (unsigned char*)d_ws, 0, 23, stream);
}
```

Baseline: 1.831 ms.

## Stage per-tile rstd, shift and gate tables in LDS and software-pipeline residual epilogue

Before each GEMM phase, the block computes per-row rstd values and per-column shift/gate/norm vectors for its first few tiles into LDS tables. The epilogues then read these from LDS instead of issuing scattered global loads, and no longer do shuffle reductions. The residual epilogue is restructured to prefetch X rows in batches ahead of processing, and argument pointers are loaded from LDS via readfirstlane. This adds a __syncthreads per phase and uses more LDS. It also adds a debug mode flag (MK_RANGE) that can skip epilogues.

Result: faster. 1.747 ms (-4.6%).

```diff
diff --git a/kernel.hip b/kernel.hip
--- a/kernel.hip
+++ b/kernel.hip
@@ -30,6 +30,7 @@
     return x * rcp_f(1.0f + __builtin_amdgcn_exp2f(x * t));
 }
 __device__ __forceinline__ float sigmoid_f(float x) { return rcp_f(1.0f + __builtin_amdgcn_exp2f(x * -1.4426950408889634f)); }
+__device__ __forceinline__ int lane_id() { return (int)__builtin_amdgcn_mbcnt_hi(~0u, __builtin_amdgcn_mbcnt_lo(~0u, 0u)); }
 __device__ __forceinline__ int cond_of_pm(int pm) { return pm < 32 ? 0 : 1 + ((pm - 32) >> 2); }
 __device__ __forceinline__ int cond_of_row(int row) { return row < MP ? 0 : 1 + ((row - MP) >> 10); }
 
@@ -38,13 +39,13 @@
 __host__ __device__ __forceinline__ int perm32(int rho) { const int n = rho >> 4, i = rho & 15; return 8 * (i >> 2) + 4 * n + (i & 3); }
 
 struct Unit { int pm, pn; };
-struct Gemm { const GAS char* A; const GAS char* Bt; int K; int lda; int ldb; size_t kstepA, hstepA, tstepA; };
+struct Gemm { const GAS char* A; const GAS char* Bt; int K; int lda; int ldb; size_t kstepA, hstepA, tstepA; int mode; };
 struct ARowMajor { static __device__ __forceinline__ unsigned voff(int R, int C, int lda) { return (unsigned)(R * lda + C) * 2u; } };
 struct AGroupChunk { static __device__ __forceinline__ unsigned voff(int R, int C, int) { return (unsigned)((((C >> 4) * NCH + (R >> 4)) * 256) + (R & 15) * 16 + (C & 15)) * 2u; } };
 __device__ inline Gemm gemm_rowmajor(const GAS void* A, int lda, const GAS void* Bt, int ldb, int K) {
-    Gemm g; g.A = (const GAS char*)A; g.Bt = (const GAS char*)Bt; g.K = K; g.lda = lda; g.ldb = ldb; g.kstepA = BK * 2; g.hstepA = (size_t)HALF * lda * 2; g.tstepA = 2 * g.hstepA; return g; }
+    Gemm g; g.A = (const GAS char*)A; g.Bt = (const GAS char*)Bt; g.K = K; g.lda = lda; g.ldb = ldb; g.kstepA = BK * 2; g.hstepA = (size_t)HALF * lda * 2; g.tstepA = 2 * g.hstepA; g.mode = 0; return g; }
 __device__ inline Gemm gemm_groupchunk(const GAS void* A, const GAS void* Bt, int ldb, int K) {
-    Gemm g; g.A = (const GAS char*)A; g.Bt = (const GAS char*)Bt; g.K = K; g.lda = 0; g.ldb = ldb; g.kstepA = (size_t)4 * NCH * 256 * 2; g.hstepA = 8 * 256 * 2; g.tstepA = 16 * 256 * 2; return g; }
+    Gemm g; g.A = (const GAS char*)A; g.Bt = (const GAS char*)Bt; g.K = K; g.lda = 0; g.ldb = ldb; g.kstepA = (size_t)4 * NCH * 256 * 2; g.hstepA = 8 * 256 * 2; g.tstepA = 16 * 256 * 2; g.mode = 0; return g; }
 
 struct StaticOrder {
     int nM, nN, nwg, G, c;
@@ -62,8 +63,8 @@
 };
 
 template <class Epi, class AL, class Sched>
-__device__ __forceinline__ void gemm_phase(LAS unsigned char* lds, const Gemm g, const Sched& S, const Epi& E) {
-    int tid = threadIdx.x; asm volatile("" : "+v"(tid));
+__device__ __forceinline__ void gemm_phase(LAS unsigned char* lds, const Gemm g, const Sched& S, const Epi& E, int wave_) {
+    int tid = wave_ * 64 + lane_id(); asm volatile("" : "+v"(tid));
     const int wid = __builtin_amdgcn_readfirstlane(tid >> 6), lane = tid & 63, wr = wid >> 2, wc = wid & 3, fr = lane & 15, fq = lane >> 4;
     const int K = g.K, nt = K / BK;
     unsigned voffA[2], voffB[2];
@@ -122,7 +123,13 @@
             PG8_WAIT_V(8); PG8_WAIT_L(0); PG8_BAR; PG8_MMA(1, 0, At, B0); PG8_MMA(1, 1, At, B1); PG8_BAR; PG8_SCHED;
         }
         if (wr == 0) PG8_BAR;
-        if constexpr (!Epi::AFTER_DRAIN) E(acc, cur, wr, wc, fr, fq);
+        int el_ = lane_id(); asm volatile("" : "+v"(el_));
+        const int efr = el_ & 15, efq = el_ >> 4;
+#ifdef MK_RANGE
+        if constexpr (!Epi::AFTER_DRAIN) { if (g.mode != 1) E(acc, cur, ui, lds, wr, wc, efr, efq); else { asm volatile("" :: "v"(acc[0][0][0][0]), "v"(acc[1][1][3][1])); } }
+#else
+        if constexpr (!Epi::AFTER_DRAIN) E(acc, cur, ui, lds, wr, wc, efr, efq);
+#endif
         if (!has_next) break;
 #pragma unroll
         for (int a = 0; a < 2; ++a)
@@ -152,30 +159,50 @@
 
 typedef const f32x4 (&AccRef)[2][2][4][2];
 
-__device__ __forceinline__ void load_rstd(const GAS float* rowss, int ns, int row0, int fq, float (&rs)[2][4]) {
-    f32x4 a[2][4];
+constexpr int PTR_OFF = STAGE_BYTES + 256 + 10240;
+__device__ __forceinline__ unsigned long long ldsptr(const LAS unsigned char* lds, int k) { const unsigned long long v = ((const LAS unsigned long long*)(lds + PTR_OFF))[k];
+    return ((unsigned long long)(unsigned)__builtin_amdgcn_readfirstlane((int)(unsigned)(v >> 32)) << 32) | (unsigned)__builtin_amdgcn_readfirstlane((int)(unsigned)v); }
+__device__ __forceinline__ const GAS float* inp(const LAS unsigned char* lds, int k) { return (const GAS float*)ldsptr(lds, k); }
+constexpr int TAB_OFF = STAGE_BYTES + 256, T_RS = TAB_OFF, T_SW = T_RS + 3072, T_GATE = T_SW + 3072, T_GSN = T_GATE + 2048;
+template <class Sched> __device__ __forceinline__ void fill_tables_in(LAS unsigned char* lds, const Sched& S, const GAS float* rowss, const GAS float* sw, int swld, int tid) {
+    LAS float* trs = (LAS float*)(lds + T_RS); LAS float* tsw = (LAS float*)(lds + T_SW);
+#pragma unroll 1
+    for (int i = 0; i < 3; ++i) { Unit u; if (!S.next(i, u)) break;
+        if (tid < 256) { const GAS f32x4* p = (const GAS f32x4*)(rowss + (size_t)(u.pm * BM + tid) * 32);
+            const f32x4 a = ((p[0] + p[1]) + (p[2] + p[3])) + ((p[4] + p[5]) + (p[6] + p[7]));
+            trs[i * 256 + tid] = rsq_f(((a[0] + a[1]) + (a[2] + a[3])) * (1.0f / D) + EPS); }
+        else tsw[i * 256 + tid - 256] = sw[(unsigned)(cond_of_pm(u.pm) * swld + u.pn * BM + tid - 256)];
+    }
+    __syncthreads();
+}
+template <int NCOL, class Sched> __device__ __forceinline__ void fill_tables_res(LAS unsigned char* lds, const Sched& S, const GAS float* gate, const GAS float* gsn, int tid) {
+    LAS float* tg = (LAS float*)(lds + T_GATE); LAS float* tn = (LAS float*)(lds + T_GSN);
+#pragma unroll 1
+    for (int i = 0; i < 2; ++i) { Unit u; if (!S.next(i, u)) break; const int ci = cond_of_pm(u.pm);
+        if (tid < NCOL) tg[i * 256 + tid] = gate[(unsigned)(ci * 6144 + u.pn * NCOL + tid)];
+        else if (tid >= 256 && tid < 256 + NCOL) tn[i * 256 + tid - 256] = gsn ? gsn[(unsigned)(ci * 1024 + u.pn * NCOL + tid - 256)] : 0.f;
+    }
+    __syncthreads();
+}
+__device__ __forceinline__ void load_rstd(const LAS unsigned char* lds, int ui, int wr, int fr, float (&rs)[2][4]) {
+    const LAS float* trs = (const LAS float*)(lds + T_RS) + ui * 256 + wr * 64 + fr;
 #pragma unroll
     for (int ai = 0; ai < 2; ++ai)
 #pragma unroll
-        for (int m = 0; m < 4; ++m) { const GAS f32x4* p = (const GAS f32x4*)(rowss + (size_t)(row0 + ai * HALF + m * 16) * 32) + fq; a[ai][m] = p[0] + p[4]; }
-#pragma unroll
-    for (int ai = 0; ai < 2; ++ai)
-#pragma unroll
-        for (int m = 0; m < 4; ++m) { float t = (a[ai][m][0] + a[ai][m][1]) + (a[ai][m][2] + a[ai][m][3]); t += __shfl_xor(t, 16); t += __shfl_xor(t, 32);
-            rs[ai][m] = rsq_f(t * (1.0f / D) + EPS); }
-}
-
-template <int ACT> struct EpiIn {
+        for (int m = 0; m < 4; ++m) rs[ai][m] = trs[ai * HALF + m * 16];
+}
+
+template <int ACT, int LDC> struct EpiIn {
     static constexpr bool PERM = true, AFTER_DRAIN = false;
-    GAS bf16_t* O; int ldc; const GAS float* rowss; int ns; const GAS float* sw; int swld; GAS float* vstat;
-    __device__ __forceinline__ void operator()(AccRef acc, const Unit& u, int wr, int wc, int fr, int fq) const {
+    GAS bf16_t* O; GAS float* vstat;
+    __device__ __forceinline__ void operator()(AccRef acc, const Unit& u, int ui, const LAS unsigned char* lds, int wr, int wc, int fr, int fq) const {
         const int row0 = u.pm * BM + wr * 64 + fr, col0 = u.pn * BM + wc * 32 + 8 * fq;
-        float rs[2][4]; load_rstd(rowss, ns, row0, fq, rs);
-        const GAS float* swp = sw + (unsigned)(cond_of_pm(u.pm) * swld + col0);
+        float rs[2][4]; load_rstd(lds, ui, wr, fr, rs);
+        const LAS float* swp = (const LAS float*)(lds + T_SW) + ui * 256 + wc * 32 + 8 * fq;
         const bool stats = ACT == 2 && u.pn >= 8;
 #pragma unroll
         for (int bj = 0; bj < 2; ++bj) {
-            const f32x4 b0 = *(const GAS f32x4*)(swp + bj * HALF), b1 = *(const GAS f32x4*)(swp + bj * HALF + 4);
+            const f32x4 b0 = *(const LAS f32x4*)(swp + bj * HALF), b1 = *(const LAS f32x4*)(swp + bj * HALF + 4);
 #pragma unroll
             for (int ai = 0; ai < 2; ++ai)
 #pragma unroll
@@ -189,7 +216,7 @@
 #pragma unroll
                         for (int j = 0; j < 4; ++j) { v0[j] = gelu_tanh(v0[j]); v1[j] = gelu_tanh(v1[j]); } }
                     u32x4 w; w.x = cvt_pk_bf16(v0[0], v0[1]); w.y = cvt_pk_bf16(v0[2], v0[3]); w.z = cvt_pk_bf16(v1[0], v1[1]); w.w = cvt_pk_bf16(v1[2], v1[3]);
-                    *(GAS u32x4*)(O + (r * (unsigned)ldc + (unsigned)(col0 + bj * HALF))) = w;
+                    *(GAS u32x4*)(O + (r * (unsigned)LDC + (unsigned)(col0 + bj * HALF))) = w;
                     if (ACT == 2) { if (stats) {
                         float a = (v0[0] + v0[1]) + (v0[2] + v0[3]) + (v1[0] + v1[1]) + (v1[2] + v1[3]);
                         float b = (v0[0] * v0[0] + v0[1] * v0[1]) + (v0[2] * v0[2] + v0[3] * v0[3]) + (v1[0] * v1[0] + v1[1] * v1[1]) + (v1[2] * v1[2] + v1[3] * v1[3]);
@@ -201,14 +228,14 @@
 };
 struct EpiU {
     static constexpr bool PERM = true, AFTER_DRAIN = false;
-    GAS bf16_t* UgS; const GAS float* rowss; const GAS float* sw;
-    __device__ __forceinline__ void operator()(AccRef acc, const Unit& u, int wr, int wc, int fr, int fq) const {
-        const int row0 = u.pm * BM + wr * 64 + fr, col0 = u.pn * BM + wc * 32 + 8 * fq;
-        float rs[2][4]; load_rstd(rowss, 16, row0, fq, rs);
-        const GAS float* swp = sw + (size_t)cond_of_pm(u.pm) * 1024 + col0;
+    GAS bf16_t* UgS;
+    __device__ __forceinline__ void operator()(AccRef acc, const Unit& u, int ui, const LAS unsigned char* lds, int wr, int wc, int fr, int fq) const {
+        const int col0 = u.pn * BM + wc * 32 + 8 * fq;
+        float rs[2][4]; load_rstd(lds, ui, wr, fr, rs);
+        const LAS float* swp = (const LAS float*)(lds + T_SW) + ui * 256 + wc * 32 + 8 * fq;
 #pragma unroll
         for (int bj = 0; bj < 2; ++bj) {
-            const f32x4 b0 = *(const GAS f32x4*)(swp + bj * HALF), b1 = *(const GAS f32x4*)(swp + bj * HALF + 4);
+            const f32x4 b0 = *(const LAS f32x4*)(swp + bj * HALF), b1 = *(const LAS f32x4*)(swp + bj * HALF + 4);
             const int g = (col0 + bj * HALF) >> 4, p0 = (col0 & 15);
 #pragma unroll
             for (int ai = 0; ai < 2; ++ai)
@@ -217,7 +244,7 @@
                     const f32x4 v0 = acc[ai][bj][m][0] * rs[ai][m] + b0, v1 = acc[ai][bj][m][1] * rs[ai][m] + b1;
                     u32x4 w; w.x = cvt_pk_bf16(v0[0], v0[1]); w.y = cvt_pk_bf16(v0[2], v0[3]); w.z = cvt_pk_bf16(v1[0], v1[1]); w.w = cvt_pk_bf16(v1[2], v1[3]);
                     const int chunk = u.pm * 16 + ai * 8 + wr * 4 + m;
-                    *(GAS u32x4*)(UgS + ((size_t)g * NCH + chunk) * 512 + fr * 16 + p0) = w;
+                    *(GAS u32x4*)(UgS + ((unsigned)(g * NCH + chunk) * 512u + (unsigned)(fr * 16 + p0))) = w;
                 }
         }
     }
@@ -260,7 +287,7 @@
 struct EpiY {
     static constexpr bool PERM = true, AFTER_DRAIN = false;
     GAS bf16_t* Zg;
-    __device__ __forceinline__ void operator()(AccRef acc, const Unit& u, int wr, int wc, int fr, int fq) const {
+    __device__ __forceinline__ void operator()(AccRef acc, const Unit& u, int ui, const LAS unsigned char* lds, int wr, int wc, int fr, int fq) const {
         const int row0 = u.pm * BM + wr * 64 + fr, col0 = wc * 32 + 8 * fq;
 #pragma unroll
         for (int ai = 0; ai < 2; ++ai)
@@ -275,42 +302,39 @@
 };
 template <bool GATED> struct EpiRes {
     static constexpr bool PERM = true, AFTER_DRAIN = false;
-    GAS float* X; GAS bf16_t* XN; const GAS float* gate; const GAS float* gsn; GAS float* rowss_next;
-    __device__ __forceinline__ void operator()(AccRef acc, const Unit& u, int wr, int wc, int fr, int fq) const {
-        constexpr int NB = GATED ? 1 : 2;
+    GAS float* X; GAS bf16_t* XN; GAS float* rowss_next; bool has_next;
+    __device__ __forceinline__ void operator()(AccRef acc, const Unit& u, int ui, const LAS unsigned char* lds, int wr, int wc, int fr, int fq) const {
+        constexpr int NB = GATED ? 1 : 2, NBATCH = 2 * NB;
         const int row0 = u.pm * BM + wr * 64 + fr, col0 = u.pn * (GATED ? HALF : BM) + wc * 32 + 8 * fq;
-        const int ci = cond_of_pm(u.pm);
-#pragma unroll
-        for (int bj = 0; bj < NB; ++bj) {
-            const int col = col0 + bj * HALF;
-            const f32x4 g0 = *(const GAS f32x4*)(gate + (size_t)ci * 6144 + col), g1 = *(const GAS f32x4*)(gate + (size_t)ci * 6144 + col + 4);
-            f32x4 n0 = {0.f, 0.f, 0.f, 0.f}, n1 = n0;
-            if (gsn) { n0 = *(const GAS f32x4*)(gsn + ci * 1024 + col); n1 = *(const GAS f32x4*)(gsn + ci * 1024 + col + 4); }
-#pragma unroll
-            for (int ai = 0; ai < 2; ++ai) {
-                f32x4 xv[4][2];
-#pragma unroll
-                for (int m = 0; m < 4; ++m) { const GAS float* xp = X + (size_t)(row0 + ai * HALF + m * 16) * D + col; xv[m][0] = *(const GAS f32x4*)xp; xv[m][1] = *(const GAS f32x4*)(xp + 4); }
-#pragma unroll
-                for (int m = 0; m < 4; ++m) {
-                    GAS float* xp = X + (size_t)(row0 + ai * HALF + m * 16) * D + col;
-                    f32x4 v0 = acc[ai][bj][m][0], v1 = acc[ai][bj][m][1];
-                    if (GATED) { const f32x4 q0 = acc[ai][1][m][0], q1 = acc[ai][1][m][1];
-#pragma unroll
-                        for (int j = 0; j < 4; ++j) { v0[j] *= sigmoid_f(q0[j]); v1[j] *= sigmoid_f(q1[j]); } }
-                    const f32x4 x0 = xv[m][0] + g0 * v0, x1 = xv[m][1] + g1 * v1;
-                    *(GAS f32x4*)xp = x0; *(GAS f32x4*)(xp + 4) = x1;
-                    if (gsn) {
-                        float a = (x0[0] * x0[0] + x0[1] * x0[1]) + (x0[2] * x0[2] + x0[3] * x0[3]) + (x1[0] * x1[0] + x1[1] * x1[1]) + (x1[2] * x1[2] + x1[3] * x1[3]);
-                        const f32x4 y0 = x0 * n0, y1 = x1 * n1;
-                        u32x4 w; w.x = cvt_pk_bf16(y0[0], y0[1]); w.y = cvt_pk_bf16(y0[2], y0[3]); w.z = cvt_pk_bf16(y1[0], y1[1]); w.w = cvt_pk_bf16(y1[2], y1[3]);
-                        *(GAS u32x4*)(XN + (size_t)(row0 + ai * HALF + m * 16) * D + col) = w;
-                        a += __shfl_xor(a, 16); a += __shfl_xor(a, 32);
-                        if (fq == 0) rowss_next[(size_t)(row0 + ai * HALF + m * 16) * 32 + (GATED ? u.pn * 4 + wc : (u.pn * 2 + bj) * 4 + wc)] = a;
-                    }
-                }
-            }
-        }
+        const LAS float* tg = (const LAS float*)(lds + T_GATE) + ui * 256 + wc * 32 + 8 * fq; const LAS float* tn = (const LAS float*)(lds + T_GSN) + ui * 256 + wc * 32 + 8 * fq;
+        f32x4 x0_[2][2], x1_[2][2], x2_[2][2];
+#define RES_LOAD(dst, b_) do { const int bj_ = (b_) / 4, ai_ = ((b_) / 2) % 2, mh_ = (b_) % 2; _Pragma("unroll") for (int mm = 0; mm < 2; ++mm) { \
+            const GAS float* xp = X + ((unsigned)(row0 + ai_ * HALF + (mh_ * 2 + mm) * 16) * (unsigned)D + (unsigned)(col0 + bj_ * HALF)); dst[mm][0] = *(const GAS f32x4*)xp; dst[mm][1] = *(const GAS f32x4*)(xp + 4); } } while (0)
+#define RES_PROC(src, b_) do { const int bj = (b_) / 4, ai = ((b_) / 2) % 2, mh = (b_) % 2; \
+            const f32x4 g0 = *(const LAS f32x4*)(tg + bj * HALF), g1 = *(const LAS f32x4*)(tg + bj * HALF + 4), n0 = *(const LAS f32x4*)(tn + bj * HALF), n1 = *(const LAS f32x4*)(tn + bj * HALF + 4); \
+            _Pragma("unroll") for (int mm = 0; mm < 2; ++mm) { const int m = mh * 2 + mm; \
+                const unsigned r = (unsigned)(row0 + ai * HALF + m * 16), off = r * (unsigned)D + (unsigned)(col0 + bj * HALF); \
+                f32x4 v0 = acc[ai][bj][m][0], v1 = acc[ai][bj][m][1]; \
+                if (GATED) { const f32x4 q0 = acc[ai][1][m][0], q1 = acc[ai][1][m][1]; \
+                    _Pragma("unroll") for (int j = 0; j < 4; ++j) { v0[j] *= sigmoid_f(q0[j]); v1[j] *= sigmoid_f(q1[j]); } } \
+                const f32x4 x0 = src[mm][0] + g0 * v0, x1 = src[mm][1] + g1 * v1; \
+                *(GAS f32x4*)(X + off) = x0; *(GAS f32x4*)(X + off + 4) = x1; \
+                if (has_next) { \
+                    float a = (x0[0] * x0[0] + x0[1] * x0[1]) + (x0[2] * x0[2] + x0[3] * x0[3]) + (x1[0] * x1[0] + x1[1] * x1[1]) + (x1[2] * x1[2] + x1[3] * x1[3]); \
+                    const f32x4 y0 = x0 * n0, y1 = x1 * n1; \
+                    u32x4 w; w.x = cvt_pk_bf16(y0[0], y0[1]); w.y = cvt_pk_bf16(y0[2], y0[3]); w.z = cvt_pk_bf16(y1[0], y1[1]); w.w = cvt_pk_bf16(y1[2], y1[3]); \
+                    *(GAS u32x4*)(XN + off) = w; \
+                    a += __shfl_xor(a, 16); a += __shfl_xor(a, 32); \
+                    if (fq == 0) rowss_next[r * 32u + (unsigned)(GATED ? u.pn * 4 + wc : (u.pn * 2 + bj) * 4 + wc)] = a; } } } while (0)
+        constexpr int NBT = 4 * NB;
+        RES_LOAD(x0_, 0); RES_LOAD(x1_, 1); RES_LOAD(x2_, 2);
+        RES_PROC(x0_, 0); RES_LOAD(x0_, 3);
+        RES_PROC(x1_, 1); if (NBT > 4) RES_LOAD(x1_, 4);
+        RES_PROC(x2_, 2); if (NBT > 4) RES_LOAD(x2_, 5);
+        RES_PROC(x0_, 3);
+        if (NBT > 4) { RES_LOAD(x0_, 6); RES_PROC(x1_, 4); RES_LOAD(x1_, 7); RES_PROC(x2_, 5); RES_PROC(x0_, 6); RES_PROC(x1_, 7); }
+#undef RES_LOAD
+#undef RES_PROC
     }
 };
 
@@ -347,10 +371,10 @@
     }
     nloc = mine > 0u ? mine : 1u; nx = cnt > 0u ? cnt : 1u;
 }
-__device__ __forceinline__ void xcd_barrier(const XcdBarrier& b) {
+__device__ __forceinline__ void xcd_barrier(const XcdBarrier& b, bool leader) {
     asm volatile("s_waitcnt vmcnt(0)" ::: "memory");
     __syncthreads();
-    if (threadIdx.x == 0) {
+    if (leader) {
         GAS unsigned* bar = b.bar; unsigned bx_ = b.x;
         asm volatile("" : "+s"(bar), "+s"(bx_));
         __builtin_amdgcn_s_waitcnt(0);
@@ -396,7 +420,7 @@
 constexpr int LDS_BYTES = 147456;
 constexpr int MISC_OFF = STAGE_BYTES;
 
-struct Args { const float* in[30]; float* out; unsigned char* ws; int ph_lo, ph_hi; };
+struct Args { const float* in[30]; float* out; unsigned char* ws; int ph_lo, ph_hi; int mode, pad; };
 
 __device__ __forceinline__ unsigned pk2(float lo, float hi) { return f2bf(lo) | (f2bf(hi) << 16); }
 __device__ __forceinline__ float wave_sum(float v) {
@@ -424,8 +448,7 @@
     asm volatile("s_waitcnt lgkmcnt(0)" ::: "memory");
 }
 
-__device__ __forceinline__ void ssm_build(const Args& a, int j, int g, LAS unsigned char* lds, GAS unsigned char* ws) {
-    const int tid = threadIdx.x;
+__device__ __forceinline__ void ssm_build(const Args& a, int j, int g, LAS unsigned char* lds, GAS unsigned char* ws, int tid) {
     LAS float* PR = (LAS float*)lds;
     LAS float* PI = PR + 2 * 17 * 64;
     LAS float* BR = PI + 2 * 17 * 64;
@@ -435,8 +458,8 @@
     LAS float* WR = CI + 2 * 16 * 64;
     LAS float* WI = WR + 2 * 64 * 16;
     LAS float* KT = WI + 2 * 64 * 16;
-    const GAS float* lam_re = ((const GAS float*)a.in[13]); const GAS float* lam_im = ((const GAS float*)a.in[14]); const GAS float* log_dt = ((const GAS float*)a.in[15]);
-    const GAS float* b_re = ((const GAS float*)a.in[16]); const GAS float* b_im = ((const GAS float*)a.in[17]); const GAS float* c_re = ((const GAS float*)a.in[18]); const GAS float* c_im = ((const GAS float*)a.in[19]); const GAS float* dsk = ((const GAS float*)a.in[20]);
+    const GAS float* lam_re = inp(lds, 13); const GAS float* lam_im = inp(lds, 14); const GAS float* log_dt = inp(lds, 15);
+    const GAS float* b_re = inp(lds, 16); const GAS float* b_im = inp(lds, 17); const GAS float* c_re = inp(lds, 18); const GAS float* c_im = inp(lds, 19); const GAS float* dsk = inp(lds, 20);
     __syncthreads();
     if (tid < 128) {
         const int k = tid >> 6, n = tid & 63, pidx = (j * 2 + k) * 64 + g;
@@ -506,7 +529,7 @@
 
 __device__ __forceinline__ void mods_task(const Args& a, GAS float* mods, LAS unsigned char* lds, int task, int tid) {
     const int cg = task % 48, l = task / 48, wave = tid >> 6, lane = tid & 63, half = lane >> 5, c4 = lane & 31;
-    const GAS float* c = ((const GAS float*)a.in[4]); const GAS float* c_ctx = ((const GAS float*)a.in[5]); const GAS float* w_mod = ((const GAS float*)a.in[6]); const GAS float* b_mod = ((const GAS float*)a.in[7]);
+    const GAS float* c = inp(lds, 4); const GAS float* c_ctx = inp(lds, 5); const GAS float* w_mod = inp(lds, 6); const GAS float* b_mod = inp(lds, 7);
     LAS float* sil = (LAS float*)lds;
     LAS float* red = sil + 5 * 1024;
     __syncthreads();
@@ -538,13 +561,13 @@
         mods[((size_t)l * 5 + ci) * 6144 + cg * 128 + cc] = t + b_mod[l * 6144 + cg * 128 + cc]; }
 }
 
-__device__ __forceinline__ void xinit_row(const Args& a, GAS float* X, int row, int lane) {
+__device__ __forceinline__ void xinit_row(const LAS unsigned char* lds, GAS float* X, int row, int lane) {
     GAS f32x4* o = (GAS f32x4*)(X + (size_t)row * D) + lane;
-    if (row < MP) { const GAS f32x4* s = (const GAS f32x4*)(((const GAS float*)a.in[0]) + (size_t)row * D) + lane;
+    if (row < MP) { const GAS f32x4* s = (const GAS f32x4*)(inp(lds, 0) + (size_t)row * D) + lane;
 #pragma unroll
         for (int q = 0; q < 4; ++q) o[64 * q] = s[64 * q];
         return; }
-    const GAS f32x4* s = (const GAS f32x4*)(((const GAS float*)a.in[1]) + (size_t)(row - MP) * D) + lane;
+    const GAS f32x4* s = (const GAS f32x4*)(inp(lds, 1) + (size_t)(row - MP) * D) + lane;
     const int t = (row - MP) & 1023; const float rr = (float)(t >> 6), cc = (float)(t & 63);
     float freq[4];
 #pragma unroll
@@ -594,19 +617,28 @@
 }
 
 constexpr int NPH = 28;
+#ifdef MK_RANGE
+#define GMODE(g) g.mode = args.mode
+#else
+#define GMODE(g)
+#endif
 #ifndef MK_ALLCG
 #define MK_ALLCG 0
 #endif
 __global__ void __launch_bounds__(512, 2) fwd(Args args) {
     extern __shared__ __attribute__((aligned(16))) unsigned char lds_raw[];
-    LAS unsigned char* lds = (LAS unsigned char*)lds_raw;
-    volatile LAS unsigned* MISC = (volatile LAS unsigned*)(lds + MISC_OFF);
+    LAS unsigned char* lds_k = (LAS unsigned char*)lds_raw;
+    volatile LAS unsigned* MISC = (volatile LAS unsigned*)(lds_k + MISC_OFF);
     const int tid = threadIdx.x, lane = tid & 63, wave = __builtin_amdgcn_readfirstlane(tid >> 6);
-    const int G = gridDim.x, bx = blockIdx.x, vcu = (G % 8 == 0) ? (bx % 8) * (G / 8) + bx / 8 : bx;
+    const int G = gridDim.x, bx = blockIdx.x;
     GAS unsigned* ctl = (GAS unsigned*)((GAS unsigned char*)args.ws + WS_CTL);
     for (int u = tid; u < 64; u += 512) MISC[u] = 0u;
-    __syncthreads();
-    XcdBarrier bar = xcd_barrier_post(ctl + CW_BAR, MISC + 8);
+    if (tid == 0) { LAS unsigned long long* pt = (LAS unsigned long long*)(lds_k + PTR_OFF);
+#pragma unroll
+        for (int k = 0; k < 30; ++k) pt[k] = (unsigned long long)args.in[k];
+        pt[30] = (unsigned long long)args.out; pt[31] = (unsigned long long)args.ws; }
+    __syncthreads();
+    (void)xcd_barrier_post(ctl + CW_BAR, MISC + 8);
 #ifdef MK_RANGE
     const int lo = args.ph_lo, hi = args.ph_hi;
 #else
@@ -614,12 +646,12 @@
 #endif
     int ph = 0;
 #define IN_PH (lo <= ph && ph < hi)
-#define SEAM() do { if (IN_PH && ph + 1 < hi) { if (ph == 0 || MK_ALLCG) cg::this_grid().sync(); else xcd_barrier(bar); } ++ph; } while (0)
-
-    const int gw = vcu * 8 + wave, NGW = G * 8;
-#define PH_PTRS() GAS unsigned char* ws = (GAS unsigned char*)args.ws; asm volatile("" : "+s"(ws)); \
-    int tid_o_ = threadIdx.x; asm volatile("" : "+v"(tid_o_)); const int tid = tid_o_, lane = tid_o_ & 63; (void)tid; (void)lane; \
-    GAS float* X = (GAS float*)args.out; GAS bf16_t* XN = (GAS bf16_t*)(ws + WS_XN); GAS float* mods = (GAS float*)(ws + WS_MODS); \
+#define SEAM() do { if (IN_PH && ph + 1 < hi) { if (ph == 0 || MK_ALLCG) cg::this_grid().sync(); else { LAS unsigned char* lds_s_ = lds_k; asm volatile("" : "+s"(lds_s_)); XcdBarrier b_; b_.bar = (GAS unsigned*)((GAS unsigned char*)ldsptr(lds_s_, 31) + WS_CTL) + CW_BAR; b_.x = xb_xcc_id(); b_.st = (volatile LAS unsigned*)(lds_s_ + MISC_OFF) + 8; xcd_barrier(b_, wave == 0 && lane_id() == 0); } } ++ph; } while (0)
+
+#define PH_PTRS() LAS unsigned char* lds = lds_k; asm volatile("" : "+s"(lds)); GAS unsigned char* ws = (GAS unsigned char*)ldsptr(lds, 31); asm volatile("" : "+s"(ws)); \
+    int tid_o_ = wave * 64 + lane_id(); asm volatile("" : "+v"(tid_o_)); const int tid = tid_o_, lane = tid_o_ & 63; (void)tid; (void)lane; \
+    const int vcu = (G % 8 == 0) ? (bx % 8) * (G / 8) + bx / 8 : bx, gw = vcu * 8 + wave, NGW = G * 8; (void)vcu; (void)gw; (void)NGW; \
+    GAS float* X = (GAS float*)ldsptr(lds, 30); GAS bf16_t* XN = (GAS bf16_t*)(ws + WS_XN); GAS float* mods = (GAS float*)(ws + WS_MODS); \
     GAS float* gsA = (GAS float*)(ws + TAB_GSA); GAS float* gsB = (GAS float*)(ws + TAB_GSB); GAS float* swA = (GAS float*)(ws + TAB_SWA); GAS float* swB = (GAS float*)(ws + TAB_SWB); \
     GAS float* rowss = (GAS float*)(ws + WS_ROWSS); GAS float* vstat = (GAS float*)(ws + WS_VSTAT); \
     GAS bf16_t* Hb = (GAS bf16_t*)(ws + WS_R); GAS bf16_t* UgS = (GAS bf16_t*)(ws + WS_R); GAS float* Sloc = (GAS float*)(ws + WS_R + 48 * MiB); GAS bf16_t* Zg = (GAS bf16_t*)(ws + WS_R + 48 * MiB); GAS bf16_t* A2 = (GAS bf16_t*)(ws + WS_R2); \
@@ -629,8 +661,8 @@
 
     if (IN_PH) { PH_PTRS();
         const bool ssm_blk = bx < 128 && G == 256;
-        if (G == 256) { if (bx < 128) ssm_build(args, bx >> 6, bx & 63, lds, ws); else for (int t = bx - 128; t < 192; t += 128) mods_task(args, mods, lds, t, tid); }
-        else { for (int t = bx; t < 128; t += G) ssm_build(args, t >> 6, t & 63, lds, ws); for (int t = bx; t < 192; t += G) mods_task(args, mods, lds, t, tid); }
+        if (G == 256) { if (bx < 128) ssm_build(args, bx >> 6, bx & 63, lds, ws, tid); else for (int t = bx - 128; t < 192; t += 128) mods_task(args, mods, lds, t, tid); }
+        else { for (int t = bx; t < 128; t += G) ssm_build(args, t >> 6, t & 63, lds, ws, tid); for (int t = bx; t < 192; t += G) mods_task(args, mods, lds, t, tid); }
         __syncthreads();
         LAS float* scr = (LAS float*)(lds + wave * 16384);
         constexpr int I_W1 = 2048, I_W2 = 2048, I_SI = 512, I_SO = 1024, I_GI = 2048, I_GO = 1024, I_CI = 1536, I_CO = 512;
@@ -640,30 +672,30 @@
         for (int rep = 0; rep < ((G == 256 && !ssm_blk) ? 2 : 1); ++rep)
         for (int it = vid0 + rep; it < NT; it += nvw) {
             int r = it;
-            if (r < 4 * I_W1) { const int l = r / I_W1; transpose_item<0>(((const GAS float*)args.in[10]) + (size_t)l * D * FF, D, FF, (GAS bf16_t*)(ws + WS_W1) + (size_t)l * D * FF, scr, r % I_W1, lane); continue; } r -= 4 * I_W1;
-            if (r < 4 * I_W2) { const int l = r / I_W2; transpose_item<0>(((const GAS float*)args.in[11]) + (size_t)l * D * FF, FF, D, (GAS bf16_t*)(ws + WS_W2) + (size_t)l * D * FF, scr, r % I_W2, lane); continue; } r -= 4 * I_W2;
-            if (r < 2 * I_SI) { const int l = r / I_SI; transpose_item<0>(((const GAS float*)args.in[12]) + (size_t)l * D * D, D, D, (GAS bf16_t*)(ws + WS_SWIN) + (size_t)l * D * D, scr, r % I_SI, lane); continue; } r -= 2 * I_SI;
-            if (r < 2 * I_SO) { const int l = r / I_SO; transpose_item<1>(((const GAS float*)args.in[21]) + (size_t)l * D * 2048, D, 2048, (GAS bf16_t*)(ws + WS_SWOUT) + (size_t)l * D * 2048, scr, r % I_SO, lane); continue; } r -= 2 * I_SO;
-            if (r < I_GI) { transpose_item<0>(((const GAS float*)args.in[22]), D, 4096, (GAS bf16_t*)(ws + WS_GWIN), scr, r, lane); continue; } r -= I_GI;
-            if (r < I_GO) { transpose_item<0>(((const GAS float*)args.in[25]), 2048, D, (GAS bf16_t*)(ws + WS_GWOUT), scr, r, lane); continue; } r -= I_GO;
-            if (r < I_CI) { transpose_item<0>(((const GAS float*)args.in[26]), D, 3072, (GAS bf16_t*)(ws + WS_CWIN), scr, r, lane); continue; } r -= I_CI;
-            transpose_item<0>(((const GAS float*)args.in[28]), D, D, (GAS bf16_t*)(ws + WS_CWOUT), scr, r, lane);
+            if (r < 4 * I_W1) { const int l = r / I_W1; transpose_item<0>(inp(lds, 10) + (size_t)l * D * FF, D, FF, (GAS bf16_t*)(ws + WS_W1) + (size_t)l * D * FF, scr, r % I_W1, lane); continue; } r -= 4 * I_W1;
+            if (r < 4 * I_W2) { const int l = r / I_W2; transpose_item<0>(inp(lds, 11) + (size_t)l * D * FF, FF, D, (GAS bf16_t*)(ws + WS_W2) + (size_t)l * D * FF, scr, r % I_W2, lane); continue; } r -= 4 * I_W2;
+            if (r < 2 * I_SI) { const int l = r / I_SI; transpose_item<0>(inp(lds, 12) + (size_t)l * D * D, D, D, (GAS bf16_t*)(ws + WS_SWIN) + (size_t)l * D * D, scr, r % I_SI, lane); continue; } r -= 2 * I_SI;
+            if (r < 2 * I_SO) { const int l = r / I_SO; transpose_item<1>(inp(lds, 21) + (size_t)l * D * 2048, D, 2048, (GAS bf16_t*)(ws + WS_SWOUT) + (size_t)l * D * 2048, scr, r % I_SO, lane); continue; } r -= 2 * I_SO;
+            if (r < I_GI) { transpose_item<0>(inp(lds, 22), D, 4096, (GAS bf16_t*)(ws + WS_GWIN), scr, r, lane); continue; } r -= I_GI;
+            if (r < I_GO) { transpose_item<0>(inp(lds, 25), 2048, D, (GAS bf16_t*)(ws + WS_GWOUT), scr, r, lane); continue; } r -= I_GO;
+            if (r < I_CI) { transpose_item<0>(inp(lds, 26), D, 3072, (GAS bf16_t*)(ws + WS_CWIN), scr, r, lane); continue; } r -= I_CI;
+            transpose_item<0>(inp(lds, 28), D, D, (GAS bf16_t*)(ws + WS_CWOUT), scr, r, lane);
         }
         {
-            const GAS float* s = ((const GAS float*)args.in[23]); GAS bf16_t* d = (GAS bf16_t*)(ws + WS_GWS);
+            const GAS float* s = inp(lds, 23); GAS bf16_t* d = (GAS bf16_t*)(ws + WS_GWS);
             for (int i = (gw * 64 + lane) * 8; i < 16 * 128 * 128; i += NGW * 64 * 8) { const f32x4 a0 = *(const GAS f32x4*)(s + i), a1 = *(const GAS f32x4*)(s + i + 4);
                 u32x4 o; o.x = pk2(a0[0], a0[1]); o.y = pk2(a0[2], a0[3]); o.z = pk2(a1[0], a1[1]); o.w = pk2(a1[2], a1[3]); *(GAS u32x4*)(d + i) = o; }
         }
-        for (int row = gw; row < M; row += NGW) xinit_row(args, X, row, lane);
+        for (int row = gw; row < M; row += NGW) xinit_row(lds, X, row, lane);
     }
     SEAM();
     if (IN_PH) { PH_PTRS();
         for (int i = gw * 64 + lane; i < 4 * 5 * 1024; i += NGW * 64) { const int l = i / 5120, ci = (i / 1024) % 5, c = i & 1023;
             const GAS float* md = mods + ((size_t)l * 5 + ci) * 6144;
-            gsA[i] = ((const GAS float*)args.in[8])[l * 1024 + c] * (1.0f + md[1024 + c]); gsB[i] = ((const GAS float*)args.in[9])[l * 1024 + c] * (1.0f + md[4 * 1024 + c]); }
+            gsA[i] = inp(lds, 8)[l * 1024 + c] * (1.0f + md[1024 + c]); gsB[i] = inp(lds, 9)[l * 1024 + c] * (1.0f + md[4 * 1024 + c]); }
         sw_mix_job(ws, mods, 0, gw, NGW, lane);
         for (int row = gw; row < M; row += 3 * NGW) {
-            const GAS float* gm = ((const GAS float*)args.in[8]);
+            const GAS float* gm = inp(lds, 8);
             f32x4 v[3][4];
 #pragma unroll
             for (int rr = 0; rr < 3; ++rr)
@@ -689,27 +721,27 @@
     for (int layer = 0; layer < 4; ++layer) {
         const int kind = layer % 3, j = layer / 3;
         if (kind == 0) {
-            if (IN_PH) { PH_PTRS(); PH_LAYER(); const Gemm g = gemm_rowmajor(XN, D, (const GAS bf16_t*)(ws + WS_SWIN) + (size_t)j * D * D, D, D); StaticOrder S; S.init(M, D, G, bx);
-                EpiU E{UgS, rs_mix, swA + layer * 5 * 4096}; gemm_phase<EpiU, ARowMajor, StaticOrder>(lds, g, S, E);
+            if (IN_PH) { PH_PTRS(); PH_LAYER(); Gemm g = gemm_rowmajor(XN, D, (const GAS bf16_t*)(ws + WS_SWIN) + (size_t)j * D * D, D, D); GMODE(g); StaticOrder S; S.init(M, D, G, bx);
+                fill_tables_in(lds, S, rs_mix, swA + layer * 5 * 4096, 1024, tid); EpiU E{UgS}; gemm_phase<EpiU, ARowMajor, StaticOrder>(lds, g, S, E, wave);
                 if (layer == 0 && bx >= 192) sw_ffn_job(ws, mods, 0, (bx - 192) * 8 + wave, (G - 192) * 8, lane); }
             SEAM();
             if (IN_PH) { PH_PTRS(); PH_LAYER(); SsmOrder S{G, bx};
-                { const Gemm g = gemm_rowmajor(UgS, 512, (const GAS bf16_t*)(ws + WS_BTS) + (size_t)j * 64 * 256 * 256, 256, 256);
-                  EpiScan E{UgS, (const GAS float*)(ws + TAB_LAMT), ((const GAS float*)args.in[2]), ((const GAS float*)args.in[3]), (GAS float*)args.out + (size_t)M * D, (GAS float*)args.out + (size_t)M * D + 32 * 2 * 2 * 64 * 64, j};
-                  gemm_phase<EpiScan, ARowMajor, SsmOrder>(lds, g, S, E); }
+                { Gemm g = gemm_rowmajor(UgS, 512, (const GAS bf16_t*)(ws + WS_BTS) + (size_t)j * 64 * 256 * 256, 256, 256); GMODE(g);
+                  EpiScan E{UgS, (const GAS float*)(ws + TAB_LAMT), inp(lds, 2), inp(lds, 3), (GAS float*)ldsptr(lds, 30) + (size_t)M * D, (GAS float*)ldsptr(lds, 30) + (size_t)M * D + 32 * 2 * 2 * 64 * 64, j};
+                  gemm_phase<EpiScan, ARowMajor, SsmOrder>(lds, g, S, E, wave); }
                 asm volatile("s_waitcnt vmcnt(0)" ::: "memory"); __syncthreads(); __builtin_amdgcn_fence(__ATOMIC_ACQUIRE, "agent"); asm volatile("s_waitcnt vmcnt(0)" ::: "memory"); __syncthreads();
-                { const Gemm g = gemm_rowmajor(UgS, 512, (const GAS bf16_t*)(ws + WS_BTY) + (size_t)j * 64 * 256 * 512, 512, 512);
-                  EpiY E{Zg}; gemm_phase<EpiY, ARowMajor, SsmOrder>(lds, g, S, E); } }
+                { Gemm g = gemm_rowmajor(UgS, 512, (const GAS bf16_t*)(ws + WS_BTY) + (size_t)j * 64 * 256 * 512, 512, 512); GMODE(g);
+                  EpiY E{Zg}; gemm_phase<EpiY, ARowMajor, SsmOrder>(lds, g, S, E, wave); } }
             SEAM();
-            if (IN_PH) { PH_PTRS(); PH_LAYER(); const Gemm g = gemm_groupchunk(Zg, (const GAS bf16_t*)(ws + WS_SWOUT) + (size_t)j * D * 2048, D, D); StaticOrder S; S.init(M, 2048, G, bx);
-                EpiRes<true> E{X, XN, modl + 2 * 1024, gsB + layer * 5 * 1024, rs_ffn}; gemm_phase<EpiRes<true>, AGroupChunk, StaticOrder>(lds, g, S, E); }
+            if (IN_PH) { PH_PTRS(); PH_LAYER(); Gemm g = gemm_groupchunk(Zg, (const GAS bf16_t*)(ws + WS_SWOUT) + (size_t)j * D * 2048, D, D); GMODE(g); StaticOrder S; S.init(M, 2048, G, bx);
+                fill_tables_res<128>(lds, S, modl + 2 * 1024, gsB + layer * 5 * 1024, tid); EpiRes<true> E{X, XN, rs_ffn, true}; gemm_phase<EpiRes<true>, AGroupChunk, StaticOrder>(lds, g, S, E, wave); }
             SEAM();
         } else if (kind == 1) {
-            if (IN_PH) { PH_PTRS(); PH_LAYER(); const Gemm g = gemm_rowmajor(XN, D, (const GAS bf16_t*)(ws + WS_GWIN), D, D); StaticOrder S; S.init(M, 4096, G, bx);
-                EpiIn<2> E{Hb, 4096, rs_mix, 16, swA + layer * 5 * 4096, 4096, vstat}; gemm_phase<EpiIn<2>, ARowMajor, StaticOrder>(lds, g, S, E); }
+            if (IN_PH) { PH_PTRS(); PH_LAYER(); Gemm g = gemm_rowmajor(XN, D, (const GAS bf16_t*)(ws + WS_GWIN), D, D); GMODE(g); StaticOrder S; S.init(M, 4096, G, bx);
+                fill_tables_in(lds, S, rs_mix, swA + layer * 5 * 4096, 4096, tid); EpiIn<2, 4096> E{Hb, vstat}; gemm_phase<EpiIn<2, 4096>, ARowMajor, StaticOrder>(lds, g, S, E, wave); }
             SEAM();
             if (IN_PH) { PH_PTRS(); PH_LAYER();
-                const GAS bf16_t* Wsb = (const GAS bf16_t*)(ws + WS_GWS); const GAS float* b_s = ((const GAS float*)args.in[24]);
+                const GAS bf16_t* Wsb = (const GAS bf16_t*)(ws + WS_GWS); const GAS float* b_s = inp(lds, 24);
                 constexpr int VST = 288;
                 for (int unit = vcu; unit < 96 * 16; unit += G) {
                     const int c = unit >> 4, g = unit & 15, row0 = c * 128;
@@ -754,15 +786,15 @@
                 __syncthreads();
             }
             SEAM();
-            if (IN_PH) { PH_PTRS(); PH_LAYER(); const Gemm g = gemm_rowmajor(A2, 2048, (const GAS bf16_t*)(ws + WS_GWOUT), 2048, 2048); StaticOrder S; S.init(M, D, G, bx);
-                EpiRes<false> E{X, XN, modl + 2 * 1024, gsB + layer * 5 * 1024, rs_ffn}; gemm_phase<EpiRes<false>, ARowMajor, StaticOrder>(lds, g, S, E); }
+            if (IN_PH) { PH_PTRS(); PH_LAYER(); Gemm g = gemm_rowmajor(A2, 2048, (const GAS bf16_t*)(ws + WS_GWOUT), 2048, 2048); GMODE(g); StaticOrder S; S.init(M, D, G, bx);
+                fill_tables_res<256>(lds, S, modl + 2 * 1024, gsB + layer * 5 * 1024, tid); EpiRes<false> E{X, XN, rs_ffn, true}; gemm_phase<EpiRes<false>, ARowMajor, StaticOrder>(lds, g, S, E, wave); }
             SEAM();
         } else {
-            if (IN_PH) { PH_PTRS(); PH_LAYER(); const Gemm g = gemm_rowmajor(XN, D, (const GAS bf16_t*)(ws + WS_CWIN), D, D); StaticOrder S; S.init(M, 3072, G, bx);
-                EpiIn<0> E{Hb, 3072, rs_mix, 16, swA + layer * 5 * 4096, 3072, nullptr}; gemm_phase<EpiIn<0>, ARowMajor, StaticOrder>(lds, g, S, E); }
+            if (IN_PH) { PH_PTRS(); PH_LAYER(); Gemm g = gemm_rowmajor(XN, D, (const GAS bf16_t*)(ws + WS_CWIN), D, D); GMODE(g); StaticOrder S; S.init(M, 3072, G, bx);
+                fill_tables_in(lds, S, rs_mix, swA + layer * 5 * 4096, 3072, tid); EpiIn<0, 3072> E{Hb, nullptr}; gemm_phase<EpiIn<0, 3072>, ARowMajor, StaticOrder>(lds, g, S, E, wave); }
             SEAM();
             if (IN_PH) { PH_PTRS(); PH_LAYER();
-                const GAS float* cw = ((const GAS float*)args.in[27]);
+                const GAS float* cw = inp(lds, 27);
                 for (int it = gw * 64 + lane; it < M * 128; it += NGW * 64) {
                     const int row = it >> 7, c8 = (it & 127) * 8;
                     const int L = row < MP ? 256 : 1024, t = row < MP ? (row & 255) : ((row - MP) & 1023);
@@ -783,20 +815,20 @@
                 }
             }
             SEAM();
-            if (IN_PH) { PH_PTRS(); PH_LAYER(); const Gemm g = gemm_rowmajor(A2, D, (const GAS bf16_t*)(ws + WS_CWOUT), D, D); StaticOrder S; S.init(M, D, G, bx);
-                EpiRes<false> E{X, XN, modl + 2 * 1024, gsB + layer * 5 * 1024, rs_ffn}; gemm_phase<EpiRes<false>, ARowMajor, StaticOrder>(lds, g, S, E); }
+            if (IN_PH) { PH_PTRS(); PH_LAYER(); Gemm g = gemm_rowmajor(A2, D, (const GAS bf16_t*)(ws + WS_CWOUT), D, D); GMODE(g); StaticOrder S; S.init(M, D, G, bx);
+                fill_tables_res<256>(lds, S, modl + 2 * 1024, gsB + layer * 5 * 1024, tid); EpiRes<false> E{X, XN, rs_ffn, true}; gemm_phase<EpiRes<false>, ARowMajor, StaticOrder>(lds, g, S, E, wave); }
             SEAM();
         }
-        if (IN_PH) { PH_PTRS(); PH_LAYER(); const Gemm g = gemm_rowmajor(XN, D, (const GAS bf16_t*)(ws + WS_W1) + (size_t)layer * D * FF, D, D); StaticOrder S; S.init(M, FF, G, bx);
-            EpiIn<1> E{Hb, FF, rs_ffn, kind == 0 ? 32 : 16, swB + layer * 5 * 4096, 4096, nullptr}; gemm_phase<EpiIn<1>, ARowMajor, StaticOrder>(lds, g, S, E); }
+        if (IN_PH) { PH_PTRS(); PH_LAYER(); Gemm g = gemm_rowmajor(XN, D, (const GAS bf16_t*)(ws + WS_W1) + (size_t)layer * D * FF, D, D); GMODE(g); StaticOrder S; S.init(M, FF, G, bx);
+            fill_tables_in(lds, S, rs_ffn, swB + layer * 5 * 4096, 4096, tid); EpiIn<1, 4096> E{Hb, nullptr}; gemm_phase<EpiIn<1, 4096>, ARowMajor, StaticOrder>(lds, g, S, E, wave); }
         SEAM();
-        if (IN_PH) { PH_PTRS(); PH_LAYER(); const Gemm g = gemm_rowmajor(Hb, FF, (const GAS bf16_t*)(ws + WS_W2) + (size_t)layer * D * FF, FF, FF); StaticOrder S; S.init(M, D, G, bx);
-            EpiRes<false> E{X, XN, modl + 5 * 1024, layer < 3 ? gsA + (layer + 1) * 5 * 1024 : nullptr, rs_next}; gemm_phase<EpiRes<false>, ARowMajor, StaticOrder>(lds, g, S, E);
+        if (IN_PH) { PH_PTRS(); PH_LAYER(); Gemm g = gemm_rowmajor(Hb, FF, (const GAS bf16_t*)(ws + WS_W2) + (size_t)layer * D * FF, FF, FF); GMODE(g); StaticOrder S; S.init(M, D, G, bx);
+            fill_tables_res<256>(lds, S, modl + 5 * 1024, layer < 3 ? gsA + (layer + 1) * 5 * 1024 : (const GAS float*)nullptr, tid); EpiRes<false> E{X, XN, rs_next, layer < 3}; gemm_phase<EpiRes<false>, ARowMajor, StaticOrder>(lds, g, S, E, wave);
             if (layer < 3 && bx >= 192) { sw_mix_job(ws, mods, layer + 1, (bx - 192) * 8 + wave, (G - 192) * 8, lane); sw_ffn_job(ws, mods, layer + 1, (bx - 192) * 8 + wave, (G - 192) * 8, lane); } }
         SEAM();
     }
     if (IN_PH) { PH_PTRS();
-        const GAS float* gf = ((const GAS float*)args.in[29]);
+        const GAS float* gf = inp(lds, 29);
         for (int row = gw; row < M; row += 3 * NGW) {
             f32x4 v[3][4];
 #pragma unroll
@@ -821,7 +853,7 @@
 #undef SEAM
 }
 
-static bool launch(void* const* d_in, float* out, unsigned char* ws, int lo, int hi, hipStream_t stream) {
+static bool launch(void* const* d_in, float* out, unsigned char* ws, int lo, int hi, hipStream_t stream, int mode = 0) {
     static int grid = 0;
     if (grid == 0) {
         int dev = 0, cus = 0, per_cu = 0;
@@ -833,7 +865,7 @@
     if (grid < 0) return false;
     Args a{};
     for (int i = 0; i < 30; ++i) a.in[i] = (const float*)d_in[i];
-    a.out = out; a.ws = ws; a.ph_lo = lo; a.ph_hi = hi;
+    a.out = out; a.ws = ws; a.ph_lo = lo; a.ph_hi = hi; a.mode = mode;
     void* kargs[] = {&a};
     const hipError_t e = hipLaunchCooperativeKernel((const void*)fwd, dim3(grid), dim3(512), kargs, LDS_BYTES, stream);
     if (e != hipSuccess) { fprintf(stderr, "cooperative launch failed: %s (grid %d)\n", hipGetErrorString(e), grid); return false; }
```
